# Kernel tuning notes

Hardware: AMD Instinct MI355X
Metric: run time of the kernel (lower is better)

The kernel has to match this reference:

```python
"""One inference step of a hybrid Griffin/Hawk-style decoder trunk (DEPTH layers) for two request groups that share the same weights.

Per layer (pre-norm, plain residual):
  h = x + W_o( sigmoid(g_lru) * (LRU_branch @ W_lru_out) + sigmoid(g_attn) * (ATTN_branch @ W_attn_out) )
  out = h + (relu(rmsnorm(h) @ W_up))^2 @ W_down
where rmsnorm(x) @ W_in is ONE combined projection whose columns are split into
[lru x-branch | lru gelu gate | q | k | v | merge gate lru | merge gate attn].
  LRU branch : width-4 causal depthwise conv -> RG-LRU (block-diagonal gates, scan over positions) -> * gelu(gate)
  ATTN branch: sliding-window (WINDOW past keys + self) GQA with ALiBi and learned per-head sinks,
               computed in banded 128-query blocks; the 16 meta tokens are global keys (always visible, no ALiBi penalty).
A final RMSNorm follows the stack. 16 learned meta tokens are prepended to prompt sequences (dropped from y_prompt).

Inputs:
  x_prompt (BATCH, SEQ, D_MODEL); x_sample (DEC_BATCH, DEC_SEQ, D_MODEL)
  cache_meta_k / cache_meta_v (DEPTH, DEC_BATCH, N_META, N_KV_HEADS, HEAD_DIM)
  cache_win_k / cache_win_v   (DEPTH, DEC_BATCH, CW, N_KV_HEADS, HEAD_DIM), CW = min(WINDOW, PAST_LEN),
                              rows at positions PAST_LEN-CW .. PAST_LEN-1
  state_conv (DEPTH, DEC_BATCH, CONV_W-1, LRU_WIDTH); state_h (DEPTH, DEC_BATCH, LRU_WIDTH)
  weights (leading DEPTH axis except meta_tokens (N_META, D_MODEL) and final_norm_g (D_MODEL,)).
Returns tuple:
  y_prompt (BATCH, SEQ, D_MODEL), y_sample (DEC_BATCH, DEC_SEQ, D_MODEL),
  meta_k_prompt, meta_v_prompt (DEPTH, BATCH, N_META, N_KV_HEADS, HEAD_DIM),
  win_k_prompt, win_v_prompt   (DEPTH, BATCH, CW, N_KV_HEADS, HEAD_DIM),
  conv_prompt (DEPTH, BATCH, CONV_W-1, LRU_WIDTH), h_prompt (DEPTH, BATCH, LRU_WIDTH),
  win_k_sample, win_v_sample   (DEPTH, DEC_BATCH, CW, N_KV_HEADS, HEAD_DIM),
  conv_sample (DEPTH, DEC_BATCH, CONV_W-1, LRU_WIDTH), h_sample (DEPTH, DEC_BATCH, LRU_WIDTH)
"""
import functools
import jax, jax.numpy as jnp
from jax import lax

D_MODEL = 2048
BATCH = 1
SEQ = 16384
DEPTH = 1
DEC_BATCH = 128
DEC_SEQ = 1
PAST_LEN = 16384

N_META = 16
LRU_WIDTH = 1024
N_LRU_BLOCKS = 8
LRU_BLOCK = LRU_WIDTH // N_LRU_BLOCKS
CONV_W = 4
LRU_C = 8.0
N_HEADS = 16
N_KV_HEADS = 4
HEAD_DIM = 64
GROUP = N_HEADS // N_KV_HEADS
ATTN_WIDTH = N_HEADS * HEAD_DIM
KV_WIDTH = N_KV_HEADS * HEAD_DIM
WINDOW = 128
BLOCK = 128
D_FF = 4 * D_MODEL
EPS = 1e-6
NEG_INF = -1e30
SPLIT_IDX = (LRU_WIDTH, 2 * LRU_WIDTH, 2 * LRU_WIDTH + ATTN_WIDTH, 2 * LRU_WIDTH + ATTN_WIDTH + KV_WIDTH, 2 * LRU_WIDTH + ATTN_WIDTH + 2 * KV_WIDTH, 2 * LRU_WIDTH + ATTN_WIDTH + 2 * KV_WIDTH + D_MODEL)
IN_WIDTH = SPLIT_IDX[-1] + D_MODEL


def rms_norm(x, g):
    xf = x.astype(jnp.float32)
    y = xf * lax.rsqrt(jnp.mean(xf * xf, axis=-1, keepdims=True) + EPS) * g.astype(jnp.float32)
    return y.astype(x.dtype)


def alibi_slopes():
    return 2.0 ** (-8.0 * jnp.arange(1, N_HEADS + 1, dtype=jnp.float32) / N_HEADS)


def sink_attention(q, k, v, dist, valid, sinks):
    qf = q.astype(jnp.float32) * (HEAD_DIM ** -0.5)
    s = jnp.einsum('...qhgd,...khd->...hgqk', qf, k.astype(jnp.float32))
    slopes = alibi_slopes().reshape(N_KV_HEADS, GROUP, 1, 1)
    s = jnp.where(valid, s - slopes * dist, NEG_INF)
    sink = sinks.astype(jnp.float32).reshape(N_KV_HEADS, GROUP, 1, 1)
    m = jnp.maximum(jnp.max(s, axis=-1, keepdims=True), sink)
    e = jnp.exp(s - m)
    p = e / (jnp.sum(e, axis=-1, keepdims=True) + jnp.exp(sink - m))
    o = jnp.einsum('...hgqk,...khd->...qhgd', p, v.astype(jnp.float32))
    return o.astype(q.dtype)


def prompt_attention(q, k, v, sinks, cache_len):
    B, T = q.shape[0], q.shape[1]
    pad = (-T) % BLOCK
    Tp = T + pad
    nb = Tp // BLOCK
    qb = jnp.pad(q, ((0, 0), (pad, 0), (0, 0), (0, 0), (0, 0))).reshape(B, nb, BLOCK, N_KV_HEADS, GROUP, HEAD_DIM)

    def band(a):
        ext = jnp.pad(a, ((0, 0), (pad + BLOCK, 0), (0, 0), (0, 0)))
        prev = ext[:, :Tp].reshape(B, nb, BLOCK, N_KV_HEADS, HEAD_DIM)
        cur = ext[:, BLOCK:].reshape(B, nb, BLOCK, N_KV_HEADS, HEAD_DIM)
        meta = jnp.broadcast_to(a[:, None, :N_META], (B, nb, N_META, N_KV_HEADS, HEAD_DIM))
        return jnp.concatenate([meta, prev, cur], axis=2)

    kb, vb = band(k), band(v)
    r = jnp.arange(BLOCK)[:, None]
    c = jnp.arange(2 * BLOCK)[None, :]
    blk = jnp.arange(nb)[:, None, None]
    q_pos = blk * BLOCK + r[None] - pad
    k_pos = (blk - 1) * BLOCK + c[None] - pad
    d = q_pos - k_pos
    band_valid = (d >= 0) & (d <= WINDOW) & (k_pos >= N_META)
    meta_valid = q_pos >= jnp.arange(N_META)
    valid = jnp.concatenate([meta_valid, band_valid], axis=-1)[:, None, None]
    dist = jnp.concatenate([jnp.zeros((BLOCK, N_META), jnp.int32), r + BLOCK - c], axis=-1).astype(jnp.float32)
    o = sink_attention(qb, kb, vb, dist, valid, sinks)
    o = o.reshape(B, Tp, ATTN_WIDTH)[:, pad:]
    return o, (k[:, :N_META], v[:, :N_META], k[:, T - cache_len:], v[:, T - cache_len:])


def sample_attention(q, k, v, meta_k, meta_v, win_k, win_v, sinks):
    B, S = q.shape[0], q.shape[1]
    Lb = win_k.shape[1]
    kw = jnp.concatenate([win_k.astype(k.dtype), k], axis=1)
    vw = jnp.concatenate([win_v.astype(v.dtype), v], axis=1)
    kc = jnp.concatenate([meta_k.astype(k.dtype), kw], axis=1)
    vc = jnp.concatenate([meta_v.astype(v.dtype), vw], axis=1)
    i = jnp.arange(S)[:, None]
    j = jnp.arange(Lb + S)[None, :]
    d = i + Lb - j
    k_pos = PAST_LEN - Lb + j
    band_valid = (d >= 0) & (d <= WINDOW) & (k_pos >= N_META)
    valid = jnp.concatenate([jnp.ones((S, N_META), bool), band_valid], axis=-1)
    dist = jnp.concatenate([jnp.zeros((S, N_META), jnp.int32), d], axis=-1).astype(jnp.float32)
    o = sink_attention(q, kc, vc, dist, valid, sinks).reshape(B, S, ATTN_WIDTH)
    return o, (kw[:, -Lb:], vw[:, -Lb:])


def causal_conv(x_ext, w, b):
    L = x_ext.shape[1] - (CONV_W - 1)
    y = x_ext[:, 0:L] * w[0]
    for t in range(1, CONV_W):
        y = y + x_ext[:, t:t + L] * w[t]
    return y + b


def block_diag(x, w, b):
    B, L = x.shape[0], x.shape[1]
    y = jnp.einsum('blni,nij->blnj', x.reshape(B, L, N_LRU_BLOCKS, LRU_BLOCK), w)
    return y.reshape(B, L, LRU_WIDTH) + b


def rg_lru(xc, h0, w_gx, b_gx, w_ga, b_ga, a_param):
    gate_x = jax.nn.sigmoid(block_diag(xc, w_gx, b_gx)).astype(jnp.float32)
    gate_a = jax.nn.sigmoid(block_diag(xc, w_ga, b_ga)).astype(jnp.float32)
    log_a = -LRU_C * gate_a * jax.nn.softplus(-a_param.astype(jnp.float32))
    a = jnp.exp(log_a)
    b = jnp.sqrt(-jnp.expm1(2.0 * log_a)) * gate_x * xc.astype(jnp.float32)

    def step(h, ab):
        a_t, b_t = ab
        h = a_t * h + b_t
        return h, h

    h_last, hs = lax.scan(step, h0.astype(jnp.float32), (jnp.swapaxes(a, 0, 1), jnp.swapaxes(b, 0, 1)))
    return jnp.swapaxes(hs, 0, 1).astype(xc.dtype), h_last.astype(h0.dtype)


def trunk_layer(x, conv_prev, h0, attend, norm1_g, w_in, conv_w, conv_b, w_gate_x, b_gate_x, w_gate_a, b_gate_a,
                lru_a_param, w_lru_out, w_attn_out, w_o, norm2_g, w_mlp_up, w_mlp_down):
    B, L = x.shape[0], x.shape[1]
    xn = rms_norm(x, norm1_g)
    proj = xn @ w_in
    xb, yb, q, k, v, g_lru, g_attn = jnp.split(proj, SPLIT_IDX, axis=-1)
    x_ext = jnp.concatenate([conv_prev.astype(xb.dtype), xb], axis=1)
    xc = causal_conv(x_ext, conv_w, conv_b)
    hs, h_last = rg_lru(xc, h0, w_gate_x, b_gate_x, w_gate_a, b_gate_a, lru_a_param)
    lru_out = jax.nn.gelu(yb) * hs
    q = q.reshape(B, L, N_KV_HEADS, GROUP, HEAD_DIM)
    k = k.reshape(B, L, N_KV_HEADS, HEAD_DIM)
    v = v.reshape(B, L, N_KV_HEADS, HEAD_DIM)
    attn_out, attn_state = attend(q, k, v)
    merged = jax.nn.sigmoid(g_lru) * (lru_out @ w_lru_out) + jax.nn.sigmoid(g_attn) * (attn_out @ w_attn_out)
    h = x + merged @ w_o
    u = jnp.square(jax.nn.relu(rms_norm(h, norm2_g) @ w_mlp_up))
    out = h + u @ w_mlp_down
    return out, x_ext[:, -(CONV_W - 1):], h_last, attn_state


def setup_inputs(seed: int = 0) -> dict:
    key = jax.random.key(seed)
    ks = jax.random.split(key, 32)
    cw = min(WINDOW, PAST_LEN)

    def nrm(k, shape, scale):
        return jax.random.normal(k, shape, jnp.float32) * scale

    u = jax.random.uniform(ks[14], (DEPTH, LRU_WIDTH), jnp.float32, 0.9, 0.999)
    s = u ** (1.0 / LRU_C)
    lru_a_param = jnp.log(s) - jnp.log1p(-s)
    return {
        "x_prompt": nrm(ks[0], (BATCH, SEQ, D_MODEL), 1.0),
        "x_sample": nrm(ks[1], (DEC_BATCH, DEC_SEQ, D_MODEL), 1.0),
        "cache_meta_k": nrm(ks[2], (DEPTH, DEC_BATCH, N_META, N_KV_HEADS, HEAD_DIM), 1.0),
        "cache_meta_v": nrm(ks[3], (DEPTH, DEC_BATCH, N_META, N_KV_HEADS, HEAD_DIM), 1.0),
        "cache_win_k": nrm(ks[4], (DEPTH, DEC_BATCH, cw, N_KV_HEADS, HEAD_DIM), 1.0),
        "cache_win_v": nrm(ks[5], (DEPTH, DEC_BATCH, cw, N_KV_HEADS, HEAD_DIM), 1.0),
        "state_conv": nrm(ks[6], (DEPTH, DEC_BATCH, CONV_W - 1, LRU_WIDTH), 1.0),
        "state_h": nrm(ks[7], (DEPTH, DEC_BATCH, LRU_WIDTH), 0.5),
        "meta_tokens": nrm(ks[8], (N_META, D_MODEL), 1.0),
        "norm1_g": 1.0 + nrm(ks[9], (DEPTH, D_MODEL), 0.02),
        "w_in": nrm(ks[10], (DEPTH, D_MODEL, IN_WIDTH), D_MODEL ** -0.5),
        "conv_w": nrm(ks[11], (DEPTH, CONV_W, LRU_WIDTH), CONV_W ** -0.5),
        "conv_b": nrm(ks[12], (DEPTH, LRU_WIDTH), 0.02),
        "w_gate_x": nrm(ks[13], (DEPTH, N_LRU_BLOCKS, LRU_BLOCK, LRU_BLOCK), LRU_BLOCK ** -0.5),
        "b_gate_x": nrm(ks[15], (DEPTH, LRU_WIDTH), 0.02),
        "w_gate_a": nrm(ks[16], (DEPTH, N_LRU_BLOCKS, LRU_BLOCK, LRU_BLOCK), LRU_BLOCK ** -0.5),
        "b_gate_a": nrm(ks[17], (DEPTH, LRU_WIDTH), 0.02),
        "lru_a_param": lru_a_param,
        "attn_sinks": nrm(ks[18], (DEPTH, N_HEADS), 0.5),
        "w_lru_out": nrm(ks[19], (DEPTH, LRU_WIDTH, D_MODEL), LRU_WIDTH ** -0.5),
        "w_attn_out": nrm(ks[20], (DEPTH, ATTN_WIDTH, D_MODEL), ATTN_WIDTH ** -0.5),
        "w_o": nrm(ks[21], (DEPTH, D_MODEL, D_MODEL), D_MODEL ** -0.5),
        "norm2_g": 1.0 + nrm(ks[22], (DEPTH, D_MODEL), 0.02),
        "w_mlp_up": nrm(ks[23], (DEPTH, D_MODEL, D_FF), D_MODEL ** -0.5),
        "w_mlp_down": nrm(ks[24], (DEPTH, D_FF, D_MODEL), D_FF ** -0.5),
        "final_norm_g": 1.0 + nrm(ks[25], (D_MODEL,), 0.02),
    }


def reference(x_prompt, x_sample, cache_meta_k, cache_meta_v, cache_win_k, cache_win_v, state_conv, state_h,
              meta_tokens, norm1_g, w_in, conv_w, conv_b, w_gate_x, b_gate_x, w_gate_a, b_gate_a, lru_a_param,
              attn_sinks, w_lru_out, w_attn_out, w_o, norm2_g, w_mlp_up, w_mlp_down, final_norm_g):
    B = x_prompt.shape[0]
    cw = min(WINDOW, PAST_LEN)
    xp = jnp.concatenate([jnp.broadcast_to(meta_tokens.astype(x_prompt.dtype)[None], (B, N_META, D_MODEL)), x_prompt], axis=1)
    xs = x_sample
    p_mk, p_mv, p_wk, p_wv, p_conv, p_h = [], [], [], [], [], []
    s_wk, s_wv, s_conv, s_h = [], [], [], []
    for l in range(DEPTH):
        lp = (norm1_g[l], w_in[l], conv_w[l], conv_b[l], w_gate_x[l], b_gate_x[l], w_gate_a[l], b_gate_a[l],
              lru_a_param[l], w_lru_out[l], w_attn_out[l], w_o[l], norm2_g[l], w_mlp_up[l], w_mlp_down[l])
        attend_p = functools.partial(prompt_attention, sinks=attn_sinks[l], cache_len=cw)
        conv0 = jnp.zeros((B, CONV_W - 1, LRU_WIDTH), xp.dtype)
        h0 = jnp.zeros((B, LRU_WIDTH), state_h.dtype)
        xp, conv_p, h_p, (mk, mv, wk, wv) = trunk_layer(xp, conv0, h0, attend_p, *lp)
        p_mk.append(mk)
        p_mv.append(mv)
        p_wk.append(wk)
        p_wv.append(wv)
        p_conv.append(conv_p)
        p_h.append(h_p)
        attend_s = functools.partial(sample_attention, meta_k=cache_meta_k[l], meta_v=cache_meta_v[l],
                                     win_k=cache_win_k[l], win_v=cache_win_v[l], sinks=attn_sinks[l])
        xs, conv_s, h_s, (wk_s, wv_s) = trunk_layer(xs, state_conv[l], state_h[l], attend_s, *lp)
        s_wk.append(wk_s)
        s_wv.append(wv_s)
        s_conv.append(conv_s)
        s_h.append(h_s)
    y_prompt = rms_norm(xp, final_norm_g)[:, N_META:]
    y_sample = rms_norm(xs, final_norm_g)
    return (y_prompt, y_sample, jnp.stack(p_mk), jnp.stack(p_mv), jnp.stack(p_wk), jnp.stack(p_wv), jnp.stack(p_conv), jnp.stack(p_h), jnp.stack(s_wk), jnp.stack(s_wv), jnp.stack(s_conv), jnp.stack(s_h))
```

## Files before the change

kernel.hip:

```cpp
#include <hip/hip_runtime.h>
#include <hip/hip_cooperative_groups.h>
#include <cstdio>
#include <cstdint>
namespace cg = cooperative_groups;

#ifndef MK_N_LAUNCHES
#define MK_N_LAUNCHES 1
#endif
constexpr int N_PHASES = 9;

namespace pg8 {
#define PG8_LAS __attribute__((address_space(3)))
typedef unsigned short bf16_t;
typedef short bf16x8 __attribute__((ext_vector_type(8)));
typedef float f32x4 __attribute__((ext_vector_type(4)));
typedef unsigned u32x4 __attribute__((ext_vector_type(4)));
constexpr int BM = 256, BK = 64, HALF = 128, HTB = HALF * BK * 2, STAGE_BYTES = 8 * HTB, NXCD = 8, WGM = 8;

__host__ __device__ __forceinline__ int lds_byte(int r, int c) { const int st = (r >> 4) * 2 + (c >> 5), rr = r & 15, cc = c & 31, ob = rr * 64 + cc * 2; return st * 1024 + (ob ^ (((ob >> 9) & 1) << 5)); }
__host__ __device__ __forceinline__ void stage_rc(int b, int& R, int& C) { const int st = b / 1024, sb = b % 1024, swz = sb ^ (((sb >> 9) & 1) << 5); R = (st >> 1) * 16 + swz / 64; C = (st & 1) * 32 + (swz % 64) / 2; }
__host__ __device__ __forceinline__ int perm32(int rho) { const int n = rho >> 4, i = rho & 15; return 8 * (i >> 2) + 4 * n + (i & 3); }

struct Unit { int pm, pn, kind; };
struct Gemm { const bf16_t* A; const bf16_t* Bt; int M, N, K; };

struct StaticOrder {
    int nM, nN, nwg, G, c;
    __host__ __device__ void init(int M, int N, int G_, int c_) { nM = M / BM; nN = N / BM; nwg = nM * nN; G = G_; c = c_; }
    __host__ __device__ bool next(int i, Unit& u) const {
        const long L = (long)i * G + c; if (L >= nwg) return false;
        int wgid = (int)L; { const int q = nwg / NXCD, r = nwg % NXCD, xcd = wgid % NXCD, off = wgid / NXCD; wgid = (xcd < r ? xcd * (q + 1) : r * (q + 1) + (xcd - r) * q) + off; }
        const int nig = WGM * nN, gid = wgid / nig, fm = gid * WGM, gsz = (nM - fm) < WGM ? (nM - fm) : WGM;
        u.pm = fm + ((wgid % nig) % gsz); u.pn = (wgid % nig) / gsz; u.kind = 0; return true;
    }
    __device__ __forceinline__ const char* a_tile(const Gemm& g, const Unit& u, size_t tstep) const { return (const char*)g.A + (size_t)u.pm * tstep; }
    __device__ __forceinline__ const char* b_tile(const Gemm& g, const Unit& u, size_t tstep) const { return (const char*)g.Bt + (size_t)u.pn * tstep; }
    __device__ __forceinline__ void a_ready(const Unit&) const {}
    __device__ __forceinline__ void done(const Unit&) const {}
};
struct ProjOrder : StaticOrder {
    int n1, vtile;
    __host__ __device__ bool next(int i, Unit& u) const {
        const long L = (long)i * G + c; if (L < nwg) return StaticOrder::next(i, u);
        if (L >= nwg + n1) return false;
        u.pm = 0; u.pn = (int)(L - nwg); u.kind = 1; return true;
    }
    __device__ __forceinline__ const char* a_tile(const Gemm& g, const Unit& u, size_t tstep) const { return u.kind ? (const char*)g.Bt + (size_t)vtile * tstep : (const char*)g.A + (size_t)u.pm * tstep; }
    __device__ __forceinline__ const char* b_tile(const Gemm& g, const Unit& u, size_t tstep) const { return u.kind ? (const char*)g.A + (size_t)u.pn * tstep : (const char*)g.Bt + (size_t)u.pn * tstep; }
};

typedef float f32x2_t __attribute__((ext_vector_type(2))); typedef __bf16 bf16x2_t __attribute__((ext_vector_type(2)));
__device__ __forceinline__ unsigned cvt_pk_bf16(float lo, float hi) { f32x2_t v = {lo, hi}; bf16x2_t b = __builtin_convertvector(v, bf16x2_t); return __builtin_bit_cast(unsigned, b); }
__device__ __forceinline__ float bf_lo(unsigned w) { return __uint_as_float(w << 16); }
__device__ __forceinline__ float bf_hi(unsigned w) { return __uint_as_float(w & 0xffff0000u); }
__device__ __forceinline__ float sigmoidf_(float x) { return __builtin_amdgcn_rcpf(1.0f + __builtin_amdgcn_exp2f(-1.4426950408889634f * x)); }

struct EpiProj {
    static constexpr bool PERM = true;
    bf16_t* O0; int ldc0; bf16_t* O1; int ldc1;
    __device__ __forceinline__ void operator()(const f32x4 (&acc)[2][2][4][2], const Unit& u, int wr, int wc, int fr, int fq) const {
        bf16_t* O = u.kind ? O1 : O0; const int ldc = u.kind ? ldc1 : ldc0;
        const int row0 = u.pm * BM + wr * 64 + fr; const int col0 = u.pn * BM + wc * 32 + 8 * fq;
#pragma unroll
        for (int ai = 0; ai < 2; ++ai)
#pragma unroll
            for (int m = 0; m < 4; ++m) { bf16_t* rowp = O + (size_t)(row0 + ai * HALF + m * 16) * ldc + col0;
#pragma unroll
                for (int bj = 0; bj < 2; ++bj) { const f32x4 v0 = acc[ai][bj][m][0], v1 = acc[ai][bj][m][1];
                    u32x4 w; w.x = cvt_pk_bf16(v0[0], v0[1]); w.y = cvt_pk_bf16(v0[2], v0[3]); w.z = cvt_pk_bf16(v1[0], v1[1]); w.w = cvt_pk_bf16(v1[2], v1[3]);
                    *(u32x4*)(rowp + bj * HALF) = w; } }
    }
};
struct BigBuf { float* main; float* tail;
    __device__ __forceinline__ float* tile(int pm) const { return pm < 64 ? main + (size_t)pm * 256 * 2048 : tail; } };
struct BigBufC { const float* main; const float* tail;
    __device__ __forceinline__ const float* tile(int pm) const { return pm < 64 ? main + (size_t)pm * 256 * 2048 : tail; } };

struct EpiGateF32 {
    static constexpr bool PERM = true;
    BigBuf T; const bf16_t* gate; int gld;
    __device__ __forceinline__ void operator()(const f32x4 (&acc)[2][2][4][2], const Unit& u, int wr, int wc, int fr, int fq) const {
        const int rl0 = wr * 64 + fr; const int col0 = u.pn * BM + wc * 32 + 8 * fq; float* tb = T.tile(u.pm);
#pragma unroll
        for (int ai = 0; ai < 2; ++ai)
#pragma unroll
            for (int m = 0; m < 4; ++m) { const int rl = rl0 + ai * HALF + m * 16; const bf16_t* gp = gate + (size_t)(u.pm * BM + rl) * gld + col0; float* tp = tb + (size_t)rl * 2048 + col0;
#pragma unroll
                for (int bj = 0; bj < 2; ++bj) { const u32x4 g = *(const u32x4*)(gp + bj * HALF); const f32x4 v0 = acc[ai][bj][m][0], v1 = acc[ai][bj][m][1];
                    f32x4 o0, o1;
                    o0[0] = sigmoidf_(bf_lo(g.x)) * v0[0]; o0[1] = sigmoidf_(bf_hi(g.x)) * v0[1]; o0[2] = sigmoidf_(bf_lo(g.y)) * v0[2]; o0[3] = sigmoidf_(bf_hi(g.y)) * v0[3];
                    o1[0] = sigmoidf_(bf_lo(g.z)) * v1[0]; o1[1] = sigmoidf_(bf_hi(g.z)) * v1[1]; o1[2] = sigmoidf_(bf_lo(g.w)) * v1[2]; o1[3] = sigmoidf_(bf_hi(g.w)) * v1[3];
                    *(f32x4*)(tp + bj * HALF) = o0; *(f32x4*)(tp + bj * HALF + 4) = o1; }
                asm volatile("" ::: "memory"); }
    }
};
struct EpiMerge {
    static constexpr bool PERM = true;
    BigBufC T; const bf16_t* gate; int gld; bf16_t* O;
    __device__ __forceinline__ void operator()(const f32x4 (&acc)[2][2][4][2], const Unit& u, int wr, int wc, int fr, int fq) const {
        const int rl0 = wr * 64 + fr; const int col0 = u.pn * BM + wc * 32 + 8 * fq; const float* tb = T.tile(u.pm);
#pragma unroll
        for (int ai = 0; ai < 2; ++ai)
#pragma unroll
            for (int m = 0; m < 4; ++m) { const int rl = rl0 + ai * HALF + m * 16; const size_t grow = (size_t)(u.pm * BM + rl);
                const bf16_t* gp = gate + grow * gld + col0; const float* tp = tb + (size_t)rl * 2048 + col0; bf16_t* op = O + grow * 2048 + col0;
#pragma unroll
                for (int bj = 0; bj < 2; ++bj) { const u32x4 g = *(const u32x4*)(gp + bj * HALF); const f32x4 t0 = *(const f32x4*)(tp + bj * HALF), t1 = *(const f32x4*)(tp + bj * HALF + 4);
                    const f32x4 v0 = acc[ai][bj][m][0], v1 = acc[ai][bj][m][1];
                    f32x4 o0, o1;
                    o0[0] = sigmoidf_(bf_lo(g.x)) * v0[0] + t0[0]; o0[1] = sigmoidf_(bf_hi(g.x)) * v0[1] + t0[1]; o0[2] = sigmoidf_(bf_lo(g.y)) * v0[2] + t0[2]; o0[3] = sigmoidf_(bf_hi(g.y)) * v0[3] + t0[3];
                    o1[0] = sigmoidf_(bf_lo(g.z)) * v1[0] + t1[0]; o1[1] = sigmoidf_(bf_hi(g.z)) * v1[1] + t1[1]; o1[2] = sigmoidf_(bf_lo(g.w)) * v1[2] + t1[2]; o1[3] = sigmoidf_(bf_hi(g.w)) * v1[3] + t1[3];
                    u32x4 w; w.x = cvt_pk_bf16(o0[0], o0[1]); w.y = cvt_pk_bf16(o0[2], o0[3]); w.z = cvt_pk_bf16(o1[0], o1[1]); w.w = cvt_pk_bf16(o1[2], o1[3]);
                    *(u32x4*)(op + bj * HALF) = w; }
                asm volatile("" ::: "memory"); }
    }
};
struct EpiResid {
    static constexpr bool PERM = true;
    BigBufC X; BigBuf Hh; bf16_t* HB; float* ss;
    __device__ __forceinline__ void operator()(const f32x4 (&acc)[2][2][4][2], const Unit& u, int wr, int wc, int fr, int fq) const {
        const int rl0 = wr * 64 + fr; const int col0 = u.pn * BM + wc * 32 + 8 * fq; const float* xb = X.tile(u.pm); float* hb_ = Hh.tile(u.pm);
#pragma unroll
        for (int ai = 0; ai < 2; ++ai)
#pragma unroll
            for (int m = 0; m < 4; ++m) { const int rl = rl0 + ai * HALF + m * 16; const size_t grow = (size_t)(u.pm * BM + rl);
                const float* xp = xb + (size_t)rl * 2048 + col0; float* hp = hb_ + (size_t)rl * 2048 + col0; bf16_t* op = HB + grow * 2048 + col0; float q = 0.f;
#pragma unroll
                for (int bj = 0; bj < 2; ++bj) { const f32x4 x0 = *(const f32x4*)(xp + bj * HALF), x1 = *(const f32x4*)(xp + bj * HALF + 4);
                    const f32x4 o0 = acc[ai][bj][m][0] + x0, o1 = acc[ai][bj][m][1] + x1;
                    q += (o0[0] * o0[0] + o0[1] * o0[1]) + (o0[2] * o0[2] + o0[3] * o0[3]) + (o1[0] * o1[0] + o1[1] * o1[1]) + (o1[2] * o1[2] + o1[3] * o1[3]);
                    *(f32x4*)(hp + bj * HALF) = o0; *(f32x4*)(hp + bj * HALF + 4) = o1;
                    u32x4 w; w.x = cvt_pk_bf16(o0[0], o0[1]); w.y = cvt_pk_bf16(o0[2], o0[3]); w.z = cvt_pk_bf16(o1[0], o1[1]); w.w = cvt_pk_bf16(o1[2], o1[3]);
                    *(u32x4*)(op + bj * HALF) = w; }
                q += __shfl_xor(q, 16); q += __shfl_xor(q, 32);
                if (fq == 0) atomicAdd(ss + grow, q);
                asm volatile("" ::: "memory"); }
    }
};
struct EpiUp {
    static constexpr bool PERM = true;
    const float* ss; bf16_t* O;
    __device__ __forceinline__ void operator()(const f32x4 (&acc)[2][2][4][2], const Unit& u, int wr, int wc, int fr, int fq) const {
        const int row0 = u.pm * BM + wr * 64 + fr; const int col0 = u.pn * BM + wc * 32 + 8 * fq;
        float rs[2][4];
#pragma unroll
        for (int ai = 0; ai < 2; ++ai)
#pragma unroll
            for (int m = 0; m < 4; ++m) rs[ai][m] = __builtin_amdgcn_rsqf(ss[row0 + ai * HALF + m * 16] * (1.0f / 2048.0f) + 1e-6f);
#pragma unroll
        for (int ai = 0; ai < 2; ++ai)
#pragma unroll
            for (int m = 0; m < 4; ++m) { bf16_t* rowp = O + (size_t)(row0 + ai * HALF + m * 16) * 8192 + col0; const float r = rs[ai][m];
#pragma unroll
                for (int bj = 0; bj < 2; ++bj) { f32x4 v0 = acc[ai][bj][m][0] * r, v1 = acc[ai][bj][m][1] * r;
#pragma unroll
                    for (int j = 0; j < 4; ++j) { const float a = fmaxf(v0[j], 0.f), b = fmaxf(v1[j], 0.f); v0[j] = a * a; v1[j] = b * b; }
                    u32x4 w; w.x = cvt_pk_bf16(v0[0], v0[1]); w.y = cvt_pk_bf16(v0[2], v0[3]); w.z = cvt_pk_bf16(v1[0], v1[1]); w.w = cvt_pk_bf16(v1[2], v1[3]);
                    *(u32x4*)(rowp + bj * HALF) = w; } }
    }
};
struct EpiDown {
    static constexpr bool PERM = true;
    BigBuf Hh;
    __device__ __forceinline__ void operator()(const f32x4 (&acc)[2][2][4][2], const Unit& u, int wr, int wc, int fr, int fq) const {
        const int rl0 = wr * 64 + fr; const int col0 = u.pn * BM + wc * 32 + 8 * fq; float* hb_ = Hh.tile(u.pm);
#pragma unroll
        for (int ai = 0; ai < 2; ++ai)
#pragma unroll
            for (int m = 0; m < 4; ++m) { const int rl = rl0 + ai * HALF + m * 16; float* hp = hb_ + (size_t)rl * 2048 + col0;
#pragma unroll
                for (int bj = 0; bj < 2; ++bj) { const f32x4 x0 = *(const f32x4*)(hp + bj * HALF), x1 = *(const f32x4*)(hp + bj * HALF + 4);
                    *(f32x4*)(hp + bj * HALF) = acc[ai][bj][m][0] + x0; *(f32x4*)(hp + bj * HALF + 4) = acc[ai][bj][m][1] + x1; }
                asm volatile("" ::: "memory"); }
    }
};

template <class Epi, class Sched, bool ALIGN_EPI = false, bool SP2 = false>
__device__ __forceinline__ void gemm_phase(PG8_LAS unsigned char* lds, const Gemm g, const Sched& S, const Epi& E) {
    const int tid = threadIdx.x, wid = __builtin_amdgcn_readfirstlane(tid >> 6), lane = tid & 63, wr = wid >> 2, wc = wid & 3, fr = lane & 15, fq = lane >> 4;
    const int K = g.K, nt = K / BK;
    unsigned voffA[2], voffB[2];
#pragma unroll
    for (int i = 0; i < 2; ++i) { int R, C; stage_rc(tid * 16 + i * 8192, R, C); const int Rb = Epi::PERM ? ((R & ~31) + perm32(R & 31)) : R;
        voffA[i] = (unsigned)(R * K + C) * 2u; voffB[i] = (unsigned)(Rb * K + C) * 2u; }
    const size_t kstep = (size_t)(BK * 2);
    const size_t hstep = (size_t)HALF * K * 2;
    const size_t tstep = 2 * hstep;
    const unsigned ldsw = (unsigned)wid * 1024u;
    const int aoff = lds_byte(wr * 64 + fr, fq * 8), boff = lds_byte(wc * 32 + fr, fq * 8);
#define PG8_SA(b, h) (((b) * 2 + (h)) * HTB)
#define PG8_SB(b, h) ((4 + (b) * 2 + (h)) * HTB)
#define PG8_STAGE(bufoff, gbase, voff) do { _Pragma("unroll") for (int _i = 0; _i < 2; ++_i) \
        __builtin_amdgcn_global_load_lds((const unsigned*)((const char*)(gbase) + (voff)[_i]), (PG8_LAS unsigned*)(lds + (bufoff) + ldsw + _i * 8192), 16, 0, 0); } while (0)
#define PG8_LDA(dst, b, h) do { _Pragma("unroll") for (int m = 0; m < 4; ++m) _Pragma("unroll") for (int k = 0; k < 2; ++k) dst[m][k] = *(const PG8_LAS bf16x8*)(lds + PG8_SA(b, h) + aoff + m * 2048 + k * 1024); } while (0)
#define PG8_LDB(dst, b, h) do { _Pragma("unroll") for (int n = 0; n < 2; ++n) _Pragma("unroll") for (int k = 0; k < 2; ++k) dst[n][k] = *(const PG8_LAS bf16x8*)(lds + PG8_SB(b, h) + boff + n * 2048 + k * 1024); } while (0)
#define PG8_MMA(ai, bj, At, Bt) do { __builtin_amdgcn_s_setprio(1); _Pragma("unroll") for (int m = 0; m < 4; ++m) _Pragma("unroll") for (int n = 0; n < 2; ++n) _Pragma("unroll") for (int k = 0; k < 2; ++k) \
        acc[ai][bj][m][n] = __builtin_amdgcn_mfma_f32_16x16x32_bf16(Bt[n][k], At[m][k], acc[ai][bj][m][n], 0, 0, 0); __builtin_amdgcn_s_setprio(0); } while (0)
#define PG8_WAIT_V(n) asm volatile("s_waitcnt vmcnt(" #n ")" ::: "memory")
#define PG8_WAIT_L(n) asm volatile("s_waitcnt lgkmcnt(" #n ")" ::: "memory")
#define PG8_BAR __builtin_amdgcn_s_barrier()
#define PG8_SCHED __builtin_amdgcn_sched_barrier(0)
    Unit cur, nxt; int ui = 0;
    if (!S.next(0, cur)) return;
    f32x4 acc[2][2][4][2];
#pragma unroll
    for (int a = 0; a < 2; ++a)
#pragma unroll
        for (int b = 0; b < 2; ++b)
#pragma unroll
            for (int m = 0; m < 4; ++m)
#pragma unroll
                for (int n = 0; n < 2; ++n) acc[a][b][m][n] = (f32x4){0.f, 0.f, 0.f, 0.f};
    bf16x8 At[4][2], B0[2][2], B1[2][2];
    const char* cA = S.a_tile(g, cur, tstep); const char* cB = S.b_tile(g, cur, tstep);
    S.a_ready(cur);
    if constexpr (SP2) {
        PG8_STAGE(PG8_SB(0, 0), cB, voffB); PG8_STAGE(PG8_SB(0, 1), cB + hstep, voffB); PG8_STAGE(PG8_SA(0, 0), cA, voffA); PG8_STAGE(PG8_SA(0, 1), cA + hstep, voffA);
        if (wr == 1) PG8_BAR;
        PG8_WAIT_V(2); PG8_BAR;
        PG8_STAGE(PG8_SB(1, 0), cB + kstep, voffB); PG8_STAGE(PG8_SA(1, 0), cA + kstep, voffA); PG8_STAGE(PG8_SB(1, 1), cB + hstep + kstep, voffB);
        PG8_WAIT_V(6); PG8_BAR;
    } else {
        PG8_STAGE(PG8_SB(0, 0), cB, voffB); PG8_STAGE(PG8_SA(0, 0), cA, voffA); PG8_STAGE(PG8_SB(0, 1), cB + hstep, voffB); PG8_STAGE(PG8_SA(0, 1), cA + hstep, voffA);
        if (wr == 1) PG8_BAR;
        PG8_WAIT_V(4); PG8_BAR;
        PG8_STAGE(PG8_SB(1, 0), cB + kstep, voffB); PG8_STAGE(PG8_SA(1, 0), cA + kstep, voffA); PG8_STAGE(PG8_SB(1, 1), cB + hstep + kstep, voffB);
        PG8_WAIT_V(6); PG8_BAR;
    }
    for (;;) {
        const bool has_next = S.next(ui + 1, nxt);
        const char* nA = has_next ? S.a_tile(g, nxt, tstep) : cA; const char* nB = has_next ? S.b_tile(g, nxt, tstep) : cB;
        for (int t = 0; t < nt; t += 2) {
            const bool last = (t == nt - 2);
            const char* a1 = cA + (size_t)(t + 1) * kstep;
            const char* a2 = last ? nA : cA + (size_t)(t + 2) * kstep; const char* b2 = last ? nB : cB + (size_t)(t + 2) * kstep;
            const char* a3 = a2 + kstep; const char* b3 = b2 + kstep;
            if (last && has_next) S.a_ready(nxt);
            if constexpr (SP2) {
            PG8_LDB(B0, 0, 0); PG8_LDB(B1, 0, 1); PG8_SCHED; PG8_LDA(At, 0, 0); PG8_STAGE(PG8_SA(1, 1), a1 + hstep, voffA);
            PG8_WAIT_V(8); PG8_WAIT_L(0); PG8_BAR; PG8_MMA(0, 0, At, B0); PG8_MMA(0, 1, At, B1); PG8_BAR; PG8_SCHED;
            PG8_LDA(At, 0, 1); PG8_STAGE(PG8_SB(0, 0), b2, voffB); PG8_STAGE(PG8_SB(0, 1), b2 + hstep, voffB); PG8_STAGE(PG8_SA(0, 0), a2, voffA);
            PG8_WAIT_V(8); PG8_WAIT_L(0); PG8_BAR; PG8_MMA(1, 0, At, B0); PG8_MMA(1, 1, At, B1); PG8_BAR; PG8_SCHED;
            PG8_LDB(B0, 1, 0); PG8_LDB(B1, 1, 1); PG8_SCHED; PG8_LDA(At, 1, 0); PG8_STAGE(PG8_SA(0, 1), a2 + hstep, voffA);
            PG8_WAIT_V(8); PG8_WAIT_L(0); PG8_BAR; PG8_MMA(0, 0, At, B0); PG8_MMA(0, 1, At, B1); PG8_BAR; PG8_SCHED;
            PG8_LDA(At, 1, 1); PG8_STAGE(PG8_SB(1, 0), b3, voffB); PG8_STAGE(PG8_SB(1, 1), b3 + hstep, voffB); PG8_STAGE(PG8_SA(1, 0), a3, voffA);
            PG8_WAIT_V(8); PG8_WAIT_L(0); PG8_BAR; PG8_MMA(1, 0, At, B0); PG8_MMA(1, 1, At, B1); PG8_BAR; PG8_SCHED;
            } else {
            PG8_LDB(B0, 0, 0); PG8_SCHED; PG8_LDA(At, 0, 0); PG8_STAGE(PG8_SA(1, 1), a1 + hstep, voffA);
            PG8_WAIT_L(8); PG8_BAR; PG8_WAIT_L(0); PG8_MMA(0, 0, At, B0); PG8_BAR; PG8_SCHED;
            PG8_LDB(B1, 0, 1); PG8_STAGE(PG8_SB(0, 0), b2, voffB);
            PG8_BAR; PG8_WAIT_L(0); PG8_MMA(0, 1, At, B1); PG8_BAR;
            PG8_LDA(At, 0, 1); PG8_STAGE(PG8_SA(0, 0), a2, voffA);
            PG8_BAR; PG8_WAIT_L(0); PG8_MMA(1, 0, At, B0); PG8_BAR; PG8_SCHED;
            PG8_STAGE(PG8_SB(0, 1), b2 + hstep, voffB);
            PG8_WAIT_V(6); PG8_BAR; PG8_MMA(1, 1, At, B1); PG8_BAR;
            PG8_LDB(B0, 1, 0); PG8_SCHED; PG8_LDA(At, 1, 0); PG8_STAGE(PG8_SA(0, 1), a2 + hstep, voffA);
            PG8_WAIT_L(8); PG8_BAR; PG8_WAIT_L(0); PG8_MMA(0, 0, At, B0); PG8_BAR; PG8_SCHED;
            PG8_LDB(B1, 1, 1); PG8_STAGE(PG8_SB(1, 0), b3, voffB);
            PG8_BAR; PG8_WAIT_L(0); PG8_MMA(0, 1, At, B1); PG8_BAR;
            PG8_LDA(At, 1, 1); PG8_STAGE(PG8_SA(1, 0), a3, voffA);
            PG8_BAR; PG8_WAIT_L(0); PG8_MMA(1, 0, At, B0); PG8_BAR; PG8_SCHED;
            PG8_STAGE(PG8_SB(1, 1), b3 + hstep, voffB);
            PG8_WAIT_V(6); PG8_BAR; PG8_MMA(1, 1, At, B1); PG8_BAR;
            }
        }
        if constexpr (ALIGN_EPI) { if (wr == 0) PG8_BAR; }
        E(acc, cur, wr, wc, fr, fq); S.done(cur);
        if (!has_next) break;
#pragma unroll
        for (int a = 0; a < 2; ++a)
#pragma unroll
            for (int b = 0; b < 2; ++b)
#pragma unroll
                for (int m = 0; m < 4; ++m)
#pragma unroll
                    for (int n = 0; n < 2; ++n) acc[a][b][m][n] = (f32x4){0.f, 0.f, 0.f, 0.f};
        cur = nxt; cA = nA; cB = nB; ++ui;
        if constexpr (ALIGN_EPI) { if (wr == 1) PG8_BAR; }
    }
    PG8_WAIT_V(0);
    if constexpr (!ALIGN_EPI) { if (wr == 0) PG8_BAR; }
    PG8_BAR;
#undef PG8_SA
#undef PG8_SB
#undef PG8_STAGE
#undef PG8_LDA
#undef PG8_LDB
#undef PG8_MMA
#undef PG8_WAIT_V
#undef PG8_WAIT_L
#undef PG8_BAR
#undef PG8_SCHED
}
}

typedef unsigned short bf16;
typedef float f32x4 __attribute__((ext_vector_type(4)));
typedef float f32x16 __attribute__((ext_vector_type(16)));
typedef short bf16x8 __attribute__((ext_vector_type(8)));
typedef unsigned u32x4 __attribute__((ext_vector_type(4)));
typedef unsigned u32x2 __attribute__((ext_vector_type(2)));
#define LAS __attribute__((address_space(3)))
#define DI __device__ __forceinline__

constexpr int DM = 2048, TX = 16384, NMETA = 16, NSAMP = 128, MROWS = 16640;
constexpr int ROW_SAMP = 16384, ROW_META = 16512, ROW_PAD = 16528;
constexpr int LRUW = 1024, INW = 7680, DFF = 8192, NWAVES = 8;
constexpr int C_XB = 0, C_YB = 1024, C_Q = 2048, C_K = 3072, C_V = 3328, C_GL = 3584, C_GA = 5632;
constexpr float RMS_EPS = 1e-6f, LOG2E = 1.4426950408889634f;
constexpr size_t O_Y = 0, O_YS = 33554432, O_MK = 33816576, O_MV = 33820672, O_WK = 33824768, O_WV = 33857536, O_CONV = 33890304, O_H = 33893376,
                 O_WKS = 33894400, O_WVS = 38088704, O_CONVS = 42283008, O_HS = 42676224, O_END = 42807296;
constexpr size_t MiB = 1u << 20;
constexpr size_t WS_WO = 1 * MiB, WS_WUP = 9 * MiB, WS_WDN = 41 * MiB, WS_WLRU = 73 * MiB, WS_WATT = 77 * MiB, WS_WG = 81 * MiB;
constexpr size_t WS_PROJ = 82 * MiB;
constexpr size_t WS_U = 82 * MiB;
constexpr size_t WS_B = 342 * MiB;
constexpr size_t WS_LRUO = WS_B, WS_ATTO = WS_B + (size_t)MROWS * 1024 * 2;
constexpr size_t WS_C = 407 * MiB;
constexpr size_t WS_WIN = WS_C, WS_VT = WS_C + 30 * MiB;
constexpr size_t WS_TAILF = 472 * MiB, WS_XTAIL = 474 * MiB, WS_AGG = 476 * MiB, WS_SS = 479 * MiB, WS_END = 480 * MiB;
constexpr int NCHUNK_SEQ = 257;
constexpr int LDS_BYTES = 147456;

struct Args { const float* in[26]; float* out; unsigned char* ws; int ph_lo, ph_hi; };

DI float bf2f(bf16 x) { return __uint_as_float((unsigned)x << 16); }
DI float bflo(unsigned w) { return __uint_as_float(w << 16); }
DI float bfhi(unsigned w) { return __uint_as_float(w & 0xffff0000u); }
DI unsigned pk2(float lo, float hi) { return pg8::cvt_pk_bf16(lo, hi); }
DI float wave_sum(float v) {
#pragma unroll
    for (int o = 1; o < 64; o <<= 1) v += __shfl_xor(v, o);
    return v;
}
DI float wave_max(float v) {
#pragma unroll
    for (int o = 1; o < 64; o <<= 1) v = fmaxf(v, __shfl_xor(v, o));
    return v;
}
DI float sigm(float x) { return __builtin_amdgcn_rcpf(1.0f + __builtin_amdgcn_exp2f(-LOG2E * x)); }
DI float gelu_tanh(float x) {
    const float y = 0.7978845608028654f * (x + 0.044715f * x * x * x);
    return x * sigm(2.0f * y);
}
DI float neg_expm1(float x) {
    if (x > -0.125f) { float p = 1.0f / 720.0f; p = p * x + 1.0f / 120.0f; p = p * x + 1.0f / 24.0f; p = p * x + 1.0f / 6.0f; p = p * x + 0.5f; p = p * x + 1.0f; return -(p * x); }
    return 1.0f - __builtin_amdgcn_exp2f(LOG2E * x);
}

DI void p0_transpose_item(const float* W, int K, int N, bf16* WT, int row_off, const float* kscale, LAS float* scr, int item, int lane) {
    const int nblk = N / 32, kb = item / nblk, nb = item % nblk, k0 = 64 * kb, n0 = 32 * nb;
#pragma unroll 8
    for (int i = 0; i < 32; ++i) { const int kk = 2 * i + (lane >> 5); float v = W[(size_t)(k0 + kk) * N + n0 + (lane & 31)]; if (kscale) v *= kscale[k0 + kk]; scr[kk * 33 + (lane & 31)] = v; }
    asm volatile("s_waitcnt lgkmcnt(0)" ::: "memory");
    const int c = lane & 7;
#pragma unroll
    for (int j = 0; j < 4; ++j) { const int n = (lane >> 3) + 8 * j; const LAS float* s = scr + (8 * c) * 33 + n;
        u32x4 o; o.x = pk2(s[0 * 33], s[1 * 33]); o.y = pk2(s[2 * 33], s[3 * 33]); o.z = pk2(s[4 * 33], s[5 * 33]); o.w = pk2(s[6 * 33], s[7 * 33]);
        *(u32x4*)(WT + (size_t)(row_off + n0 + n) * K + k0 + 8 * c) = o; }
    asm volatile("s_waitcnt lgkmcnt(0)" ::: "memory");
}
DI void p0_norm_row(const float* xrow, const float* g, bf16* orow, float* xcopy, int lane) {
    f32x4 v[8]; float s = 0.f;
#pragma unroll
    for (int j = 0; j < 8; ++j) { v[j] = xrow ? *((const f32x4*)xrow + lane + 64 * j) : (f32x4){0.f, 0.f, 0.f, 0.f}; s += (v[j].x * v[j].x + v[j].y * v[j].y) + (v[j].z * v[j].z + v[j].w * v[j].w); }
    if (xcopy) {
#pragma unroll
        for (int j = 0; j < 8; ++j) *((f32x4*)xcopy + lane + 64 * j) = v[j]; }
    const float r = __builtin_amdgcn_rsqf(wave_sum(s) * (1.0f / DM) + RMS_EPS);
#pragma unroll
    for (int j = 0; j < 8; ++j) { const f32x4 gg = *((const f32x4*)g + lane + 64 * j); const f32x4 o = v[j] * r * gg;
        u32x2 w; w.x = pk2(o.x, o.y); w.y = pk2(o.z, o.w); *((u32x2*)orow + lane + 64 * j) = w; }
}

DI int crow(int r, int hi) { return (r & 3) + 8 * (r >> 2) + 4 * hi; }
constexpr int KS_STRIDE = 144, VT_STRIDE = 584, ATT_KS = 0, ATT_VT = 288 * KS_STRIDE  , ATT_LDS = ATT_VT + 64 * VT_STRIDE;
DI void attn_unit(LAS unsigned char* lds, const bf16* proj, const bf16* Vt, bf16* atto, const float* sinks, int qb, int g) {
    const int tid = threadIdx.x, lane = tid & 63, r32 = lane & 31, hi = lane >> 5; const int wave = __builtin_amdgcn_readfirstlane(tid >> 6);
    const int tok0 = 128 * (qb - 1);
    for (int i = tid; i < 288 * 8; i += 512) {
        const int kk = i >> 3, ch = i & 7; u32x4 v = (u32x4){0u, 0u, 0u, 0u};
        if (kk < 272) { int row = (kk < 256) ? tok0 + kk : ROW_META + (kk - 256); if (row < 0) row = 0;
            v = *(const u32x4*)(proj + (size_t)row * INW + C_K + g * 64 + ch * 8); }
        *(LAS u32x4*)(lds + ATT_KS + kk * KS_STRIDE + ch * 16) = v;
    }
    for (int i = tid; i < 64 * 36; i += 512) {
        const int d = i / 36, kc = i - d * 36; u32x4 v = (u32x4){0u, 0u, 0u, 0u};
        if (kc < 34) { const int row = (kc < 32) ? tok0 + 8 * kc : ROW_META + 8 * (kc - 32);
            if (row >= 0) v = *(const u32x4*)(Vt + (size_t)(g * 64 + d) * MROWS + row); }
        LAS u32x2* dst = (LAS u32x2*)(lds + ATT_VT + d * VT_STRIDE + kc * 16);
        dst[0] = (u32x2){v.x, v.y}; dst[1] = (u32x2){v.z, v.w};
    }
    __syncthreads();
    constexpr float C1 = 0.125f * LOG2E;
#pragma unroll 1
    for (int tsk = wave; tsk < 16; tsk += 8) {
        const int hh = tsk & 3, sl = tsk >> 2, h = 4 * g + hh;
        const float sl2 = __builtin_amdgcn_exp2f(-0.5f * (float)(h + 1)) * LOG2E;
        const float sink2 = sinks[h] * LOG2E;
        const int tok = 128 * qb + 32 * sl + r32;
        bf16x8 qf[4];
#pragma unroll
        for (int ks = 0; ks < 4; ++ks) qf[ks] = *(const bf16x8*)(proj + (size_t)tok * INW + C_Q + h * 64 + 16 * ks + 8 * hi);
        f32x16 S[6];
#pragma unroll
        for (int t = 0; t < 6; ++t) {
            const int base = (t < 5) ? 32 * (sl + t) : 256;
            f32x16 a = {};
#pragma unroll
            for (int ks = 0; ks < 4; ++ks) { const bf16x8 kf = *(const LAS bf16x8*)(lds + ATT_KS + (base + r32) * KS_STRIDE + (16 * ks + 8 * hi) * 2);
                a = __builtin_amdgcn_mfma_f32_32x32x16_bf16(kf, qf[ks], a, 0, 0, 0); }
            S[t] = a; __builtin_amdgcn_sched_barrier(0);
        }
        int rb = r32 - 4 * hi; asm volatile("" : "+v"(rb));
        const float negb = -sl2 * (float)rb;
        float mx = sink2;
#pragma unroll
        for (int t = 0; t < 6; ++t) {
            const bool tile_dead = (t < 5) && (qb == 0) && (sl + t < 4);
#pragma unroll
            for (int r = 0; r < 16; ++r) {
                const int cc = (r & 3) + 8 * (r >> 2);
                float v; bool ok;
                if (t < 5) { v = fmaf(S[t][r], C1, fmaf(-sl2, (float)(128 - 32 * t - cc), negb));
                             ok = !tile_dead && (t != 0 || rb <= cc) && (t != 4 || cc <= rb); }
                else { v = S[t][r] * C1; ok = (r < 8); }
                v = ok ? v : -1e30f; S[t][r] = v; mx = fmaxf(mx, v);
            }
        }
        mx = fmaxf(mx, __shfl_xor(mx, 32));
        float sum = 0.f;
#pragma unroll
        for (int t = 0; t < 6; ++t)
#pragma unroll
            for (int r = 0; r < 16; ++r) { const float e = __builtin_amdgcn_exp2f(S[t][r] - mx); S[t][r] = e; sum += e; }
        sum += __shfl_xor(sum, 32);
        const float inv = 1.0f / (sum + __builtin_amdgcn_exp2f(sink2 - mx));
        f32x16 O[2]; O[0] = (f32x16){}; O[1] = (f32x16){};
#pragma unroll
        for (int t = 0; t < 6; ++t) {
            const int base = (t < 5) ? 32 * (sl + t) : 256;
#pragma unroll
            for (int ks = 0; ks < 2; ++ks) {
                u32x4 pw; pw.x = pk2(S[t][8 * ks + 0] * inv, S[t][8 * ks + 1] * inv); pw.y = pk2(S[t][8 * ks + 2] * inv, S[t][8 * ks + 3] * inv);
                pw.z = pk2(S[t][8 * ks + 4] * inv, S[t][8 * ks + 5] * inv); pw.w = pk2(S[t][8 * ks + 6] * inv, S[t][8 * ks + 7] * inv);
                const bf16x8 pb = __builtin_bit_cast(bf16x8, pw);
#pragma unroll
                for (int dt = 0; dt < 2; ++dt) {
                    const LAS unsigned char* vp = lds + ATT_VT + (r32 + 32 * dt) * VT_STRIDE + (base + 16 * ks + 4 * hi) * 2;
                    const u32x2 v0 = *(const LAS u32x2*)vp, v1 = *(const LAS u32x2*)(vp + 16);
                    const u32x4 vw = (u32x4){v0.x, v0.y, v1.x, v1.y};
                    O[dt] = __builtin_amdgcn_mfma_f32_32x32x16_bf16(__builtin_bit_cast(bf16x8, vw), pb, O[dt], 0, 0, 0);
                }
                __builtin_amdgcn_sched_barrier(0);
            }
        }
        bf16* op = atto + (size_t)tok * 1024 + h * 64;
#pragma unroll
        for (int dt = 0; dt < 2; ++dt)
#pragma unroll
            for (int gq = 0; gq < 4; ++gq) { u32x2 w; w.x = pk2(O[dt][4 * gq + 0], O[dt][4 * gq + 1]); w.y = pk2(O[dt][4 * gq + 2], O[dt][4 * gq + 3]);
                *(u32x2*)(op + 32 * dt + 8 * gq + 4 * hi) = w; }
    }
    __syncthreads();
}

constexpr int SA_HALF = 24576, SA_SC = 1024, SA_RED = 4096;
DI void sample_attn_item(LAS unsigned char* lds, const bf16* proj, const float* cmk, const float* cmv, const float* cwk, const float* cwv, const float* sinks,
                         bf16* atto, float* out_wk, float* out_wv, int b, int gp) {
    const int tid = threadIdx.x, th = tid & 255, lane = tid & 63; const int half = __builtin_amdgcn_readfirstlane(tid >> 8);
    const int g = 2 * gp + half;
    LAS unsigned char* hl = lds + half * SA_HALF;
    LAS float* qs = (LAS float*)hl; LAS float* sc = (LAS float*)(hl + SA_SC); LAS float* red = (LAS float*)(hl + SA_RED);
    const size_t row = (size_t)(ROW_SAMP + b);
    { const int hh = th >> 6, d = th & 63; qs[hh * 64 + d] = bf2f(proj[row * INW + C_Q + (4 * g + hh) * 64 + d]); }
    __syncthreads();
    const int d4 = th & 15, jg = th >> 4;
    float sl[4];
#pragma unroll
    for (int hh = 0; hh < 4; ++hh) sl[hh] = __builtin_amdgcn_exp2f(-0.5f * (float)(4 * g + hh + 1));
    {
        f32x4 kv[9];
#pragma unroll
        for (int m = 0; m < 9; ++m) { const int j = jg + 16 * m;
            const float* kp = (j < 16) ? cmk + ((size_t)(b * 16 + j) * 4 + g) * 64 : cwk + ((size_t)(b * 128 + (j - 16)) * 4 + g) * 64;
            kv[m] = *((const f32x4*)kp + d4); }
        f32x4 qv[4];
#pragma unroll
        for (int hh = 0; hh < 4; ++hh) qv[hh] = *(const LAS f32x4*)(qs + hh * 64 + 4 * d4);
#pragma unroll
        for (int m = 0; m < 9; ++m) { const int j = jg + 16 * m;
            if (j >= 17) *((f32x4*)(out_wk + ((size_t)(b * 128 + (j - 17)) * 4 + g) * 64) + d4) = kv[m];
            const float dist = (j < 16) ? 0.f : (float)(144 - j);
#pragma unroll
            for (int hh = 0; hh < 4; ++hh) { float sdot = qv[hh].x * kv[m].x + qv[hh].y * kv[m].y + qv[hh].z * kv[m].z + qv[hh].w * kv[m].w;
                sdot += __shfl_xor(sdot, 1); sdot += __shfl_xor(sdot, 2); sdot += __shfl_xor(sdot, 4); sdot += __shfl_xor(sdot, 8);
                if (d4 == 0) sc[hh * 160 + j] = sdot * 0.125f - sl[hh] * dist; } }
        const u32x2 w = *((const u32x2*)(proj + row * INW + C_K + g * 64) + d4); const f32x4 kn = (f32x4){bflo(w.x), bfhi(w.x), bflo(w.y), bfhi(w.y)};
        if (th < 16) *((f32x4*)(out_wk + ((size_t)(b * 128 + 127) * 4 + g) * 64) + d4) = kn;
#pragma unroll
        for (int hh = 0; hh < 4; ++hh) { float sdot = qv[hh].x * kn.x + qv[hh].y * kn.y + qv[hh].z * kn.z + qv[hh].w * kn.w;
            sdot += __shfl_xor(sdot, 1); sdot += __shfl_xor(sdot, 2); sdot += __shfl_xor(sdot, 4); sdot += __shfl_xor(sdot, 8);
            if (th == 0) sc[hh * 160 + 144] = sdot * 0.125f; }
    }
    __syncthreads();
    {
        const int hh = th >> 6; const float sink = sinks[4 * g + hh];
        float v[3]; float mx = sink;
#pragma unroll
        for (int rr = 0; rr < 3; ++rr) { const int j = lane + 64 * rr; v[rr] = (j < 145) ? sc[hh * 160 + j] : -1e30f; mx = fmaxf(mx, v[rr]); }
        mx = wave_max(mx);
        float sum = 0.f;
#pragma unroll
        for (int rr = 0; rr < 3; ++rr) { v[rr] = __builtin_amdgcn_exp2f((v[rr] - mx) * LOG2E); sum += v[rr]; }
        sum = wave_sum(sum);
        const float inv = 1.0f / (sum + __builtin_amdgcn_exp2f((sink - mx) * LOG2E));
#pragma unroll
        for (int rr = 0; rr < 3; ++rr) { const int j = lane + 64 * rr; if (j < 145) sc[hh * 160 + j] = v[rr] * inv; }
    }
    __syncthreads();
    {
        f32x4 vv[9];
#pragma unroll
        for (int m = 0; m < 9; ++m) { const int j = jg + 16 * m;
            const float* vp = (j < 16) ? cmv + ((size_t)(b * 16 + j) * 4 + g) * 64 : cwv + ((size_t)(b * 128 + (j - 16)) * 4 + g) * 64;
            vv[m] = *((const f32x4*)vp + d4); }
        f32x4 o[4]; o[0] = o[1] = o[2] = o[3] = (f32x4){0.f, 0.f, 0.f, 0.f};
#pragma unroll
        for (int m = 0; m < 9; ++m) { const int j = jg + 16 * m;
            if (j >= 17) *((f32x4*)(out_wv + ((size_t)(b * 128 + (j - 17)) * 4 + g) * 64) + d4) = vv[m];
#pragma unroll
            for (int hh = 0; hh < 4; ++hh) o[hh] += vv[m] * sc[hh * 160 + j]; }
        if (th < 16) { const u32x2 w = *((const u32x2*)(proj + row * INW + C_V + g * 64) + d4); const f32x4 vn = (f32x4){bflo(w.x), bfhi(w.x), bflo(w.y), bfhi(w.y)};
            *((f32x4*)(out_wv + ((size_t)(b * 128 + 127) * 4 + g) * 64) + d4) = vn;
#pragma unroll
            for (int hh = 0; hh < 4; ++hh) o[hh] += vn * sc[hh * 160 + 144]; }
#pragma unroll
        for (int hh = 0; hh < 4; ++hh) *(LAS f32x4*)(red + (jg * 16 + d4) * 16 + hh * 4) = o[hh];
    }
    __syncthreads();
    { const int hh = th >> 6, d = th & 63; float acc = 0.f;
#pragma unroll
      for (int grp = 0; grp < 16; ++grp) acc += red[(grp * 16 + (d >> 2)) * 16 + hh * 4 + (d & 3)];
      atto[row * 1024 + (4 * g + hh) * 64 + d] = (bf16)(pk2(acc, 0.f) & 0xffffu); }
    __syncthreads();
}

constexpr int SK_KC = 512, SK_STRIDE = 1040, SK_BUF = 32 * SK_STRIDE;
template <class F> DI void skinny_task(LAS unsigned char* lds, const bf16* A, int lda, const bf16* Wt, int ldw, int n0, int k0, int klen, F epi) {
    const int tid = threadIdx.x, lane = tid & 63, l15 = lane & 15, kq = lane >> 4; const int wave = __builtin_amdgcn_readfirstlane(tid >> 6);
    typedef float f32x4v __attribute__((ext_vector_type(4)));
    const int wcol = tid >> 4, wpart = tid & 15;
    const bf16* wsrc = Wt + (size_t)(n0 + wcol) * ldw + k0 + wpart * 8;
    const bf16* asrc = A + (size_t)(16 * wave + l15) * lda + k0 + 8 * kq;
    const int nch = klen / SK_KC;
    u32x4 wreg[4];
#pragma unroll
    for (int i = 0; i < 4; ++i) wreg[i] = *(const u32x4*)(wsrc + i * 128);
#pragma unroll
    for (int i = 0; i < 4; ++i) *(LAS u32x4*)(lds + wcol * SK_STRIDE + (wpart + 16 * i) * 16) = wreg[i];
    __syncthreads();
    f32x4v acc0 = {0.f, 0.f, 0.f, 0.f}, acc1 = {0.f, 0.f, 0.f, 0.f};
#pragma unroll 1
    for (int c = 0; c < nch; ++c) {
        const bool more = (c + 1 < nch);
        if (more) {
#pragma unroll
            for (int i = 0; i < 4; ++i) wreg[i] = *(const u32x4*)(wsrc + (size_t)(c + 1) * SK_KC + i * 128); }
        bf16x8 af[16];
#pragma unroll
        for (int sI = 0; sI < 16; ++sI) af[sI] = *(const bf16x8*)(asrc + (size_t)c * SK_KC + 32 * sI);
        const LAS unsigned char* wb = lds + (c & 1) * SK_BUF;
#pragma unroll
        for (int sI = 0; sI < 16; ++sI) {
            const bf16x8 b0 = *(const LAS bf16x8*)(wb + l15 * SK_STRIDE + (32 * sI + 8 * kq) * 2);
            const bf16x8 b1 = *(const LAS bf16x8*)(wb + (16 + l15) * SK_STRIDE + (32 * sI + 8 * kq) * 2);
            acc0 = __builtin_amdgcn_mfma_f32_16x16x32_bf16(af[sI], b0, acc0, 0, 0, 0);
            acc1 = __builtin_amdgcn_mfma_f32_16x16x32_bf16(af[sI], b1, acc1, 0, 0, 0);
        }
        if (more) {
#pragma unroll
            for (int i = 0; i < 4; ++i) *(LAS u32x4*)(lds + ((c + 1) & 1) * SK_BUF + wcol * SK_STRIDE + (wpart + 16 * i) * 16) = wreg[i]; }
        __syncthreads();
    }
#pragma unroll
    for (int r = 0; r < 4; ++r) { const int row = 16 * wave + 4 * kq + r; epi(row, n0 + l15, acc0[r]); epi(row, n0 + 16 + l15, acc1[r]); }
}

constexpr int LRU_G = 0;
constexpr int LRU_XCB = 65536;
constexpr int LRU_COMP = 82944;
constexpr int LRU_CARRY = 87040;
constexpr int LRU_CARRY2 = 96256;
constexpr int LRU_LDS = 100352;
struct LruP { const bf16* proj; const bf16* wg; const float* conv_w; const float* conv_b; const float* bgx; const float* bga; const float* aparam;
              const float* state_conv; const float* state_h; float* agg; bf16* lruo; float* out_hs; };
template <int MODE>
DI void lru_unit(LAS unsigned char* lds, const LruP& P, int seqc  , int n, const LAS float* carry) {
    const int tid = threadIdx.x, lane = tid & 63; const int wave = __builtin_amdgcn_readfirstlane(tid >> 6);
    typedef float f32x2v __attribute__((ext_vector_type(2)));
    LAS float* G = (LAS float*)(lds + LRU_G); LAS float* XE = G; LAS f32x2v* COMP = (LAS f32x2v*)(lds + LRU_COMP);
    const int nrows = (MODE != 2 && seqc == 0) ? 16 : 64;
    const int row0 = (MODE == 2) ? ROW_SAMP + 64 * seqc : (seqc == 0 ? ROW_META : 64 * (seqc - 1));
    const int ch = tid & 127, cg = n * 128 + ch; const int seg = __builtin_amdgcn_readfirstlane(tid >> 7);
    const int r32 = lane & 31, hi = lane >> 5;
    bf16x8 bw[8];
    { const bf16* wp = P.wg + ((size_t)(n * 256 + 32 * wave + r32)) * 128 + 8 * hi;
#pragma unroll
      for (int ks = 0; ks < 8; ++ks) bw[ks] = *(const bf16x8*)(wp + 16 * ks); }
    float yv[16];
    if (MODE != 0) {
#pragma unroll
        for (int k = 0; k < 16; ++k) yv[k] = bf2f(P.proj[(size_t)(row0 + 16 * seg + k) * INW + C_YB + cg]); }
    if (MODE != 2) {
        for (int i = tid; i < 67 * 16; i += 512) { const int e = i >> 4, c8 = (i & 15) * 8; const int t = e - 3; u32x4 v = (u32x4){0u, 0u, 0u, 0u};
            if (t < nrows) { int row = -1;
                if (seqc == 0) { if (t >= 0) row = ROW_META + t; }
                else { const int tokn = 64 * (seqc - 1) + t; row = (tokn >= 0) ? tokn : ROW_META + 16 + tokn; }
                if (row >= 0) v = *(const u32x4*)(P.proj + (size_t)row * INW + C_XB + n * 128 + c8); }
            *(LAS f32x4*)(XE + e * 128 + c8) = (f32x4){bflo(v.x), bfhi(v.x), bflo(v.y), bfhi(v.y)};
            *(LAS f32x4*)(XE + e * 128 + c8 + 4) = (f32x4){bflo(v.z), bfhi(v.z), bflo(v.w), bfhi(v.w)}; }
        __syncthreads();
    }
    float xc[16];
    { const float w0 = P.conv_w[0 * LRUW + cg], w1 = P.conv_w[1 * LRUW + cg], w2 = P.conv_w[2 * LRUW + cg], w3 = P.conv_w[3 * LRUW + cg], cb = P.conv_b[cg];
      if (MODE != 2) {
          float x0 = XE[(16 * seg + 0) * 128 + ch], x1 = XE[(16 * seg + 1) * 128 + ch], x2 = XE[(16 * seg + 2) * 128 + ch];
#pragma unroll
          for (int k = 0; k < 16; ++k) { const float x3 = XE[(16 * seg + k + 3) * 128 + ch]; xc[k] = w0 * x0 + w1 * x1 + w2 * x2 + w3 * x3 + cb; x0 = x1; x1 = x2; x2 = x3; }
      } else {
#pragma unroll
          for (int k = 0; k < 16; ++k) { const int t = 16 * seg + k; const int b = 64 * seqc + t; const float* scp = P.state_conv + (size_t)b * 3 * LRUW + cg;
              xc[k] = w0 * scp[0] + w1 * scp[LRUW] + w2 * scp[2 * LRUW] + w3 * bf2f(P.proj[(size_t)(row0 + t) * INW + C_XB + cg]) + cb; }
      }
#pragma unroll
      for (int k = 0; k < 16; ++k) { const int t = 16 * seg + k; if (t >= nrows) xc[k] = 0.f;
          *(LAS bf16*)(lds + LRU_XCB + t * 272 + ch * 2) = (bf16)(pk2(xc[k], 0.f) & 0xffffu); } }
    __syncthreads();
    { f32x16 acc0 = {}, acc1 = {};
#pragma unroll
      for (int ks = 0; ks < 8; ++ks) {
          const bf16x8 a0 = *(const LAS bf16x8*)(lds + LRU_XCB + r32 * 272 + (16 * ks + 8 * hi) * 2);
          const bf16x8 a1 = *(const LAS bf16x8*)(lds + LRU_XCB + (r32 + 32) * 272 + (16 * ks + 8 * hi) * 2);
          acc0 = __builtin_amdgcn_mfma_f32_32x32x16_bf16(a0, bw[ks], acc0, 0, 0, 0);
          acc1 = __builtin_amdgcn_mfma_f32_32x32x16_bf16(a1, bw[ks], acc1, 0, 0, 0);
      }
      const int col = 32 * wave + r32;
      const float bias = (wave < 4) ? P.bgx[n * 128 + col] : P.bga[n * 128 + col - 128];
#pragma unroll
      for (int r = 0; r < 16; ++r) { const int t = crow(r, hi); G[t * 256 + col] = sigm(acc0[r] + bias); G[(t + 32) * 256 + col] = sigm(acc1[r] + bias); }
    }
    __syncthreads();
    float av[16], bv[16];
    { const float ap = P.aparam[cg]; const float ex = __expf(-ap);
      const float sp = (ex < 0.03f) ? ex * (1.0f - ex * (0.5f - ex * (0.333333333f - ex * (0.25f - ex * 0.2f)))) : logf(1.0f + ex);
#pragma unroll
      for (int k = 0; k < 16; ++k) { const int t = 16 * seg + k;
          const float gx = G[t * 256 + ch], ga = G[t * 256 + 128 + ch];
          const float loga = -8.0f * ga * sp; av[k] = __builtin_amdgcn_exp2f(LOG2E * loga); bv[k] = sqrtf(neg_expm1(2.0f * loga)) * gx * xc[k];
          if (MODE != 2 && t >= nrows) { av[k] = 1.f; bv[k] = 0.f; } } }
    if (MODE == 2) {
#pragma unroll
        for (int k = 0; k < 16; ++k) { const int t = 16 * seg + k; const int b = 64 * seqc + t;
            const float h = av[k] * P.state_h[(size_t)b * LRUW + cg] + bv[k]; P.out_hs[(size_t)b * LRUW + cg] = h;
            P.lruo[(size_t)(row0 + t) * 1024 + cg] = (bf16)(pk2(gelu_tanh(yv[k]) * h, 0.f) & 0xffffu); }
        __syncthreads();
        return;
    }
    { float p = 1.f, h = 0.f;
#pragma unroll
      for (int k = 0; k < 16; ++k) { h = av[k] * h + bv[k]; p *= av[k]; }
      COMP[seg * 128 + ch] = (f32x2v){p, h}; }
    __syncthreads();
    if (MODE == 0) {
        if (seg == 3) { float p = 1.f, h = 0.f;
#pragma unroll
            for (int sI = 0; sI < 4; ++sI) { const f32x2v c = COMP[sI * 128 + ch]; h = c.x * h + c.y; p *= c.x; }
            P.agg[((size_t)seqc * 2 + 0) * LRUW + cg] = p; P.agg[((size_t)seqc * 2 + 1) * LRUW + cg] = h; }
    } else {
        float h = carry[ch];
        for (int sI = 0; sI < seg; ++sI) { const f32x2v c = COMP[sI * 128 + ch]; h = c.x * h + c.y; }
#pragma unroll
        for (int k = 0; k < 16; ++k) { h = av[k] * h + bv[k];
            P.lruo[(size_t)(row0 + 16 * seg + k) * 1024 + cg] = (bf16)(pk2(gelu_tanh(yv[k]) * h, 0.f) & 0xffffu); }
    }
}

#define RLX_AGENT __ATOMIC_RELAXED, __HIP_MEMORY_SCOPE_AGENT
#define XB_TMO      128
#define XB_XCNT(j)  (256  + 64 * (j))
#define XB_XSUB(j)  (1280 + 64 * (j))
#define XB_XGEN(j)  (2304 + 64 * (j))
#define XB_TOP      3328
#define XB_TOPGEN   3392
#define XCD_BAR_WORDS 3456
#define XB_SPIN_CAP (1u << 18)
DI unsigned xb_ld(unsigned* p)              { return __hip_atomic_load(p, __ATOMIC_RELAXED, __HIP_MEMORY_SCOPE_AGENT); }
DI unsigned xb_add(unsigned* p, unsigned v) { return __hip_atomic_fetch_add(p, v, __ATOMIC_RELAXED, __HIP_MEMORY_SCOPE_AGENT); }
DI unsigned xb_xcc_id() { return (unsigned)__builtin_amdgcn_s_getreg((3 << 11) | 20) & 0xFu; }
#define XB_SPIN(cond, bar) do { unsigned _sp = 0; while (cond) { __builtin_amdgcn_s_sleep(1); \
    if ((++_sp & 255u) == 0u) { if (xb_ld(&(bar)[XB_TMO])) break; if (_sp > XB_SPIN_CAP) { atomicAdd(&(bar)[XB_TMO], 1u); break; } } } } while (0)
struct XcdBarrier { unsigned* bar; unsigned x; volatile LAS unsigned* st; };
DI XcdBarrier xcd_barrier_post(unsigned* bar, volatile LAS unsigned* st) {
    XcdBarrier b; b.bar = bar; b.x = xb_xcc_id(); b.st = st;
    if (threadIdx.x == 0) (void)xb_add(&bar[XB_XCNT(b.x)], 1u);
    return b;
}
DI void xcd_barrier_complete(unsigned* bar, unsigned x, unsigned& nloc, unsigned& nx) {
    const unsigned Gn = gridDim.x * gridDim.y * gridDim.z;
    unsigned sum, cnt, mine, sp = 0u;
    for (;;) {
        sum = 0u; cnt = 0u; mine = 0u;
#pragma unroll
        for (unsigned j = 0; j < 16; ++j) { const unsigned c = xb_ld(&bar[XB_XCNT(j)]); sum += c; cnt += (c > 0u) ? 1u : 0u; mine = (j == x) ? c : mine; }
        if (sum == Gn) break;
        __builtin_amdgcn_s_sleep(1);
        if ((++sp & 255u) == 0u) { if (xb_ld(&bar[XB_TMO])) break; if (sp > XB_SPIN_CAP) { atomicAdd(&bar[XB_TMO], 1u); break; } }
    }
    nloc = mine > 0u ? mine : 1u; nx = cnt > 0u ? cnt : 1u;
}
DI void xcd_barrier(const XcdBarrier& b) {
    asm volatile("s_waitcnt vmcnt(0)" ::: "memory");
    __syncthreads();
    if (threadIdx.x == 0) {
        unsigned* bar = b.bar;
        __builtin_amdgcn_s_waitcnt(0);
        unsigned nloc = b.st[0], nx = b.st[1];
        if (nloc == 0u) { xcd_barrier_complete(bar, b.x, nloc, nx); b.st[0] = nloc; b.st[1] = nx; }
        const unsigned old = xb_add(&bar[XB_XSUB(b.x)], 1u);
        const unsigned gen = old / nloc;
        if (old + 1u == (gen + 1u) * nloc) {
            __builtin_amdgcn_fence(__ATOMIC_RELEASE, "agent");
            asm volatile("s_waitcnt vmcnt(0)" ::: "memory");
            const unsigned og = xb_add(&bar[XB_TOP], 1u);
            const unsigned tg = og / nx;
            if (og + 1u == (tg + 1u) * nx) xb_add(&bar[XB_TOPGEN], 1u);
            else XB_SPIN(xb_ld(&bar[XB_TOPGEN]) == tg, bar);
            __builtin_amdgcn_fence(__ATOMIC_ACQUIRE, "agent");
            xb_add(&bar[XB_XGEN(b.x)], 1u);
            asm volatile("s_waitcnt vmcnt(0)" ::: "memory");
        } else {
            XB_SPIN(xb_ld(&bar[XB_XGEN(b.x)]) == gen, bar);
            __builtin_amdgcn_fence(__ATOMIC_ACQUIRE, "agent");
            asm volatile("s_waitcnt vmcnt(0)" ::: "memory");
        }
    }
    __syncthreads();
}
constexpr int MISC_OFF = 131072 + 320;
constexpr size_t WS_CTL = 0, CTL_ZERO_BYTES = 65536;
constexpr int CW_BAR = 4096;

typedef const Args __attribute__((address_space(4)))* KArgs;
#define KA() ({ KArgs p_ = (KArgs)__builtin_amdgcn_kernarg_segment_ptr(); asm volatile("" : "+s"(p_)); p_; })
__global__ void __launch_bounds__(NWAVES * 64, 2) griffin_fwd(Args args) {
    extern __shared__ __attribute__((aligned(16))) unsigned char lds_raw[];
    LAS unsigned char* lds = (LAS unsigned char*)lds_raw;
    const int tid = threadIdx.x, lane = tid & 63; const int wave = __builtin_amdgcn_readfirstlane(tid >> 6);
#define G ((int)gridDim.x)
#define bx ((int)blockIdx.x)
#define gw (bx * NWAVES + wave)
#define NGW (G * NWAVES)
#define ws (ka->ws)
#define out (ka->out)
#define x_prompt (ka->in[0])
#define x_sample (ka->in[1])
#define Wo_t ((bf16*)(ws + WS_WO))
#define Wup_t ((bf16*)(ws + WS_WUP))
#define Wdn_t ((bf16*)(ws + WS_WDN))
#define Wlru_t ((bf16*)(ws + WS_WLRU))
#define Watt_t ((bf16*)(ws + WS_WATT))
#define Wg_t ((bf16*)(ws + WS_WG))
#define Win_t ((bf16*)(ws + WS_WIN))
#define XN ((bf16*)(ws + WS_B))
#define PROJ ((bf16*)(ws + WS_PROJ))
#define VT ((bf16*)(ws + WS_VT))
#define LRUO ((bf16*)(ws + WS_LRUO))
#define ATTO ((bf16*)(ws + WS_ATTO))
#define MERGED ((bf16*)(ws + WS_C))
#define HB ((bf16*)(ws + WS_B))
#define UB ((bf16*)(ws + WS_U))
#define TAILF ((float*)(ws + WS_TAILF))
#define XTAIL ((float*)(ws + WS_XTAIL))
#define AGG ((float*)(ws + WS_AGG))
#define SS ((float*)(ws + WS_SS))
#define PART ((float*)(ws + WS_C))
    int lo, hi_ph; { const KArgs ka = KA(); lo = ka->ph_lo; hi_ph = ka->ph_hi; }
#if MK_N_LAUNCHES == 1 && !defined(ALL_CG_SYNC)
    if (tid < 32) ((LAS unsigned*)(lds + MISC_OFF))[tid] = 0u;
    __syncthreads();
    XcdBarrier xbar; { const KArgs ka = KA(); xbar = xcd_barrier_post((unsigned*)(ws + WS_CTL) + CW_BAR, (volatile LAS unsigned*)(lds + MISC_OFF) + 8); }
#endif
#ifndef DUP_PHASE
#define DUP_PHASE -1
#endif
#ifndef P2_PARTS
#define P2_PARTS 31
#endif
#ifndef PH_MASK
#define PH_MASK 0x1ff
#endif
#define IN(k) (((PH_MASK >> (k)) & 1) && lo <= (k) && (k) < hi_ph)
#if MK_N_LAUNCHES == 1
#if defined(ALL_CG_SYNC)
#define GRID_BAR(k) do { if (IN(k) && IN((k) + 1)) { cg::this_grid().sync(); } } while (0)
#else
#define GRID_BAR(k) do { if (IN(k) && IN((k) + 1)) { if ((k) == 0) cg::this_grid().sync(); else xcd_barrier(xbar); } } while (0)
#endif
#else
#define GRID_BAR(k) do { } while (0)
#endif

    if (IN(0)) {
        const KArgs ka = KA();
        LAS float* scr = (LAS float*)(lds + wave * 16384);
        constexpr int I_IN = 32 * 240, I_O = 32 * 64, I_UP = 32 * 256, I_DN = 128 * 64, I_L = 16 * 64, I_G = 128;
        constexpr int NITEMS = I_IN + I_O + I_UP + I_DN + 2 * I_L + I_G;
        for (int it = gw; it < NITEMS; it += NGW) {
            int r = it;
            if (r < I_IN) { p0_transpose_item(ka->in[10], DM, INW, Win_t, 0, nullptr, scr, r, lane); continue; } r -= I_IN;
            if (r < I_O) { p0_transpose_item(ka->in[21], DM, DM, Wo_t, 0, nullptr, scr, r, lane); continue; } r -= I_O;
            if (r < I_UP) { p0_transpose_item(ka->in[23], DM, DFF, Wup_t, 0, ka->in[22], scr, r, lane); continue; } r -= I_UP;
            if (r < I_DN) { p0_transpose_item(ka->in[24], DFF, DM, Wdn_t, 0, nullptr, scr, r, lane); continue; } r -= I_DN;
            if (r < I_L) { p0_transpose_item(ka->in[19], LRUW, DM, Wlru_t, 0, nullptr, scr, r, lane); continue; } r -= I_L;
            if (r < I_L) { p0_transpose_item(ka->in[20], LRUW, DM, Watt_t, 0, nullptr, scr, r, lane); continue; } r -= I_L;
            { const int nb = r >> 4, which = (r >> 3) & 1, sub = r & 7;
              p0_transpose_item((which ? ka->in[15] : ka->in[13]) + (size_t)nb * 128 * 128, 128, 128, Wg_t + (size_t)nb * 256 * 128, which * 128, nullptr, scr, sub, lane); }
        }
        for (int m = gw; m < MROWS; m += NGW) {
            const float* xr = (m < TX) ? x_prompt + (size_t)m * DM : (m < ROW_META) ? x_sample + (size_t)(m - ROW_SAMP) * DM : (m < ROW_PAD) ? ka->in[8] + (size_t)(m - ROW_META) * DM : nullptr;
            p0_norm_row(xr, ka->in[9], XN + (size_t)m * DM, (m >= TX) ? XTAIL + (size_t)(m - TX) * DM : nullptr, lane);
        }
        for (int i = bx * 512 + tid; i < MROWS; i += G * 512) SS[i] = 0.f;
    }
    GRID_BAR(0);

    if (IN(1)) {
        const KArgs ka = KA();
        pg8::Gemm g{XN, Win_t, MROWS, INW, DM};
        pg8::ProjOrder S; S.init(MROWS, INW, G, bx); S.n1 = MROWS / 256; S.vtile = C_V / 256;
        pg8::EpiProj E{PROJ, INW, VT, MROWS};
        pg8::gemm_phase<pg8::EpiProj, pg8::ProjOrder, true, true>(lds, g, S, E);
    }
    GRID_BAR(1);

    if (IN(2)) {
        const KArgs ka = KA();
        if (P2_PARTS & 1) for (int u = bx; u < 512; u += G) attn_unit(lds, PROJ, VT, ATTO, ka->in[18], u >> 2, u & 3);
        LruP LP{PROJ, Wg_t, ka->in[11], ka->in[12], ka->in[14], ka->in[16], ka->in[17], ka->in[6], ka->in[7], AGG, LRUO, out + O_HS};
        if (P2_PARTS & 2) for (int u = bx; u < NCHUNK_SEQ * 8; u += G) lru_unit<0>(lds, LP, u >> 3, u & 7, nullptr);
        if (P2_PARTS & 4) { const int u = bx - (G - 16); if (u >= 0) lru_unit<2>(lds, LP, u >> 3, u & 7, nullptr); }
        if (P2_PARTS & 8) for (int u = bx; u < 256; u += G) sample_attn_item(lds, PROJ, ka->in[2], ka->in[3], ka->in[4], ka->in[5], ka->in[18], ATTO, out + O_WKS, out + O_WVS, u >> 1, u & 1);
        const int gt = bx * 512 + tid, NT = G * 512;
        for (int i = gt; i < 16 * 256; i += NT) { const int r = i >> 8, c = i & 255; out[O_MK + i] = bf2f(PROJ[(size_t)(ROW_META + r) * INW + C_K + c]); out[O_MV + i] = bf2f(PROJ[(size_t)(ROW_META + r) * INW + C_V + c]); }
        for (int i = gt; i < 128 * 256; i += NT) { const int r = i >> 8, c = i & 255; out[O_WK + i] = bf2f(PROJ[(size_t)(TX - 128 + r) * INW + C_K + c]); out[O_WV + i] = bf2f(PROJ[(size_t)(TX - 128 + r) * INW + C_V + c]); }
        for (int i = gt; i < 3 * 1024; i += NT) { const int r = i >> 10, c = i & 1023; out[O_CONV + i] = bf2f(PROJ[(size_t)(TX - 3 + r) * INW + C_XB + c]); }
        for (int i = gt; i < 128 * 3 * 1024; i += NT) { const int b = i / 3072, r = (i / 1024) % 3, c = i & 1023;
            out[O_CONVS + i] = (r < 2) ? ka->in[6][((size_t)b * 3 + r + 1) * LRUW + c] : bf2f(PROJ[(size_t)(ROW_SAMP + b) * INW + C_XB + c]); }
        for (int i = gt; i < 128 * 128; i += NT) { const int row = ROW_META + (i >> 7), c8 = (i & 127) * 8;
            *(u32x4*)(ATTO + (size_t)row * 1024 + c8) = (u32x4){0u, 0u, 0u, 0u}; *(u32x4*)(LRUO + (size_t)row * 1024 + c8) = (u32x4){0u, 0u, 0u, 0u}; }
    }
    GRID_BAR(2);

    if (IN(3)) {
        const KArgs ka = KA();
        LruP LP{PROJ, Wg_t, ka->in[11], ka->in[12], ka->in[14], ka->in[16], ka->in[17], ka->in[6], ka->in[7], AGG, LRUO, out + O_HS};
        const int n = bx & 7, cb = bx >> 3, cstep = G >> 3;
        LAS float* carry = (LAS float*)(lds + LRU_CARRY2);
        {
            typedef float f32x2v __attribute__((ext_vector_type(2)));
            LAS f32x2v* RC = (LAS f32x2v*)(lds + LRU_CARRY);
            for (int task = tid; task < 9 * 128; task += 512) { const int rj = task >> 7, chn = task & 127;
                const int k0 = (rj == 0) ? 0 : cb + 1 + cstep * (rj - 1), k1 = (rj == 8) ? NCHUNK_SEQ : cb + 1 + cstep * rj;
                float p = 1.f, h = 0.f; const float* ap = AGG + (size_t)k0 * 2 * LRUW + n * 128 + chn;
                int k = k0;
                for (; k + 8 <= k1; k += 8) { float a8[8], b8[8];
#pragma unroll
                    for (int q = 0; q < 8; ++q) { a8[q] = ap[(size_t)(2 * q) * LRUW]; b8[q] = ap[(size_t)(2 * q + 1) * LRUW]; }
#pragma unroll
                    for (int q = 0; q < 8; ++q) { h = a8[q] * h + b8[q]; p *= a8[q]; }
                    ap += 16 * LRUW; }
                for (; k < k1; ++k) { const float a1 = ap[0], b1 = ap[LRUW]; h = a1 * h + b1; p *= a1; ap += 2 * LRUW; }
                RC[rj * 128 + chn] = (f32x2v){p, h}; }
            __syncthreads();
            if (tid < 128) { float h = 0.f;
#pragma unroll
                for (int rj = 0; rj < 9; ++rj) { const f32x2v c = RC[rj * 128 + tid]; h = c.x * h + c.y; if (rj < 8) carry[rj * 128 + tid] = h; }
                if (cb == 0) out[O_H + n * 128 + tid] = h; }
        }
        { int slot = 0; for (int c = cb; c < 256; c += cstep, ++slot) lru_unit<1>(lds, LP, c + 1, n, carry + slot * 128); }
        for (int t = bx; t < 64; t += G)
            skinny_task(lds, ATTO + (size_t)ROW_SAMP * 1024, 1024, Watt_t, 1024, 32 * t, 0, 1024, [&](int row, int col, float v) {
                TAILF[(size_t)row * DM + col] = sigm(bf2f(PROJ[(size_t)(ROW_SAMP + row) * INW + C_GA + col])) * v; });
        pg8::Gemm g{ATTO, Watt_t, TX, DM, 1024}; pg8::StaticOrder S; S.init(TX, DM, G, bx);
        pg8::EpiGateF32 E{pg8::BigBuf{out + O_Y, TAILF}, PROJ + C_GA, INW};
        pg8::gemm_phase<pg8::EpiGateF32, pg8::StaticOrder, true, true>(lds, g, S, E);
    }
    GRID_BAR(3);

    if (IN(4)) {
        const KArgs ka = KA();
        for (int t = bx; t < 64; t += G)
            skinny_task(lds, LRUO + (size_t)ROW_SAMP * 1024, 1024, Wlru_t, 1024, 32 * t, 0, 1024, [&](int row, int col, float v) {
                const float o = sigm(bf2f(PROJ[(size_t)(ROW_SAMP + row) * INW + C_GL + col])) * v + TAILF[(size_t)row * DM + col];
                MERGED[(size_t)(ROW_SAMP + row) * DM + col] = (bf16)(pk2(o, 0.f) & 0xffffu); });
        pg8::Gemm g{LRUO, Wlru_t, TX, DM, 1024}; pg8::StaticOrder S; S.init(TX, DM, G, bx);
        pg8::EpiMerge E{pg8::BigBufC{out + O_Y, TAILF}, PROJ + C_GL, INW, MERGED};
        pg8::gemm_phase<pg8::EpiMerge, pg8::StaticOrder, true, true>(lds, g, S, E);
    }
    GRID_BAR(4);

    if (IN(5)) {
        const KArgs ka = KA();
        for (int t = bx; t < 64; t += G)
            skinny_task(lds, MERGED + (size_t)ROW_SAMP * DM, DM, Wo_t, DM, 32 * t, 0, DM, [&](int row, int col, float v) {
                const float h = XTAIL[(size_t)row * DM + col] + v;
                TAILF[(size_t)row * DM + col] = h; HB[(size_t)(ROW_SAMP + row) * DM + col] = (bf16)(pk2(h, 0.f) & 0xffffu);
                float q = h * h; q += __shfl_xor(q, 1); q += __shfl_xor(q, 2); q += __shfl_xor(q, 4); q += __shfl_xor(q, 8);
                if ((threadIdx.x & 15) == 0) atomicAdd(SS + ROW_SAMP + row, q); });
        pg8::Gemm g{MERGED, Wo_t, TX, DM, DM}; pg8::StaticOrder S; S.init(TX, DM, G, bx);
        pg8::EpiResid E{pg8::BigBufC{x_prompt, XTAIL}, pg8::BigBuf{out + O_Y, TAILF}, HB, SS};
        pg8::gemm_phase<pg8::EpiResid, pg8::StaticOrder, true, true>(lds, g, S, E);
    }
    GRID_BAR(5);

    if (IN(6)) {
        const KArgs ka = KA();
        for (int t = bx; t < 256; t += G)
            skinny_task(lds, HB + (size_t)ROW_SAMP * DM, DM, Wup_t, DM, 32 * t, 0, DM, [&](int row, int col, float v) {
                const float a = fmaxf(v * __builtin_amdgcn_rsqf(SS[ROW_SAMP + row] * (1.0f / DM) + RMS_EPS), 0.f);
                UB[(size_t)(ROW_SAMP + row) * DFF + col] = (bf16)(pk2(a * a, 0.f) & 0xffffu); });
        pg8::Gemm g{HB, Wup_t, TX, DFF, DM}; pg8::StaticOrder S; S.init(TX, DFF, G, bx);
        pg8::EpiUp E{SS, UB};
        pg8::gemm_phase<pg8::EpiUp, pg8::StaticOrder, true, true>(lds, g, S, E);
    }
    GRID_BAR(6);

    if (IN(7)) {
        const KArgs ka = KA();
        for (int t = bx; t < 256; t += G) { const int ksp = t >> 6;
            skinny_task(lds, UB + (size_t)ROW_SAMP * DFF, DFF, Wdn_t, DFF, 32 * (t & 63), 2048 * ksp, 2048, [&](int row, int col, float v) {
                PART[((size_t)ksp * 128 + row) * DM + col] = v; }); }
        pg8::Gemm g{UB, Wdn_t, TX, DM, DFF}; pg8::StaticOrder S; S.init(TX, DM, G, bx);
#if DUP_PHASE == 7
        if (lo == 0) { pg8::EpiProj E0{HB, DM, HB, DM}; pg8::gemm_phase<pg8::EpiProj, pg8::StaticOrder, true, true>(lds, g, S, E0); } else
#endif
        { pg8::EpiDown E{pg8::BigBuf{out + O_Y, TAILF}};
        pg8::gemm_phase<pg8::EpiDown, pg8::StaticOrder, true, true>(lds, g, S, E); }
    }
    GRID_BAR(7);

    if (IN(8)) {
        const KArgs ka = KA();
        const float* gf = ka->in[25];
        for (int m = gw; m < TX + NSAMP; m += NGW) {
            const bool smp = (m >= TX);
            const float* src = smp ? TAILF + (size_t)(m - TX) * DM : out + O_Y + (size_t)m * DM;
            float* dst = smp ? out + O_YS + (size_t)(m - TX) * DM : out + O_Y + (size_t)m * DM;
            f32x4 v[8]; float s = 0.f;
#pragma unroll
            for (int j = 0; j < 8; ++j) { v[j] = *((const f32x4*)src + lane + 64 * j);
                if (smp) {
#pragma unroll
                    for (int ks = 0; ks < 4; ++ks) v[j] += *((const f32x4*)(PART + ((size_t)ks * 128 + (m - TX)) * DM) + lane + 64 * j); }
                s += (v[j].x * v[j].x + v[j].y * v[j].y) + (v[j].z * v[j].z + v[j].w * v[j].w); }
            const float r = __builtin_amdgcn_rsqf(wave_sum(s) * (1.0f / DM) + RMS_EPS);
#pragma unroll
            for (int j = 0; j < 8; ++j) { const f32x4 gg = *((const f32x4*)gf + lane + 64 * j); *((f32x4*)dst + lane + 64 * j) = v[j] * r * gg; }
        }
    }
#undef IN
#undef GRID_BAR
#undef G
#undef bx
#undef gw
#undef NGW
#undef ws
#undef out
#undef x_prompt
#undef x_sample
}

extern "C" void kernel_launch(void* const* d_in, const int* in_sizes, int n_in, void* d_out, int out_size, void* d_ws, size_t ws_size, hipStream_t stream) {
    static int grid = 0;
    if (grid == 0) {
        if (n_in != 26 || (size_t)out_size != O_END || ws_size < WS_END) { fprintf(stderr, "kernel_launch: unexpected shapes (n_in %d, out %d, ws %zu)\n", n_in, out_size, ws_size); grid = -1; return; }
        int dev = 0, cus = 0, per_cu = 0;
        if (hipGetDevice(&dev) != hipSuccess || hipDeviceGetAttribute(&cus, hipDeviceAttributeMultiprocessorCount, dev) != hipSuccess) { grid = -1; return; }
        if (hipFuncSetAttribute((const void*)griffin_fwd, hipFuncAttributeMaxDynamicSharedMemorySize, LDS_BYTES) != hipSuccess) { fprintf(stderr, "kernel_launch: hipFuncSetAttribute failed\n"); grid = -1; return; }
        if (hipOccupancyMaxActiveBlocksPerMultiprocessor(&per_cu, (const void*)griffin_fwd, NWAVES * 64, LDS_BYTES) != hipSuccess || per_cu < 1) { fprintf(stderr, "kernel_launch: occupancy query says %d\n", per_cu); (void)hipGetLastError(); grid = -1; return; }
        grid = cus;
        if (grid % 8 != 0 || grid > 256) { fprintf(stderr, "kernel_launch: unexpected CU count %d\n", cus); if (grid > 256) grid = 256; }
    }
    if (grid < 0) return;
    Args a{};
    for (int i = 0; i < 26; ++i) a.in[i] = (const float*)d_in[i];
    a.out = (float*)d_out; a.ws = (unsigned char*)d_ws;
    if (MK_N_LAUNCHES == 1) {
        const int ncut = (DUP_PHASE >= 0) ? 2 : 1;
        const int kd = DUP_PHASE % 100;
        for (int li = 0; li < ncut; ++li) {
            if (ncut == 1) { a.ph_lo = 0; a.ph_hi = N_PHASES; }
            else if (li == 0) { a.ph_lo = 0; a.ph_hi = kd + 1; }
            else { a.ph_lo = (DUP_PHASE >= 100) ? kd + 1 : kd; a.ph_hi = N_PHASES; }
            if (hipMemsetAsync((char*)d_ws + WS_CTL, 0, CTL_ZERO_BYTES, stream) != hipSuccess) { fprintf(stderr, "kernel_launch: hipMemsetAsync failed\n"); return; }
            if (li == 1 && DUP_PHASE == 5) (void)hipMemsetAsync((char*)d_ws + WS_SS, 0, (size_t)MROWS * 4, stream);
            void* kargs[] = {&a};
            hipError_t e = hipLaunchCooperativeKernel((const void*)griffin_fwd, dim3(grid), dim3(NWAVES * 64), kargs, LDS_BYTES, stream);
            if (e != hipSuccess) fprintf(stderr, "kernel_launch: cooperative launch failed: %s (grid %d)\n", hipGetErrorString(e), grid);
        }
    } else {
        for (int p = 0; p < N_PHASES; ++p) { a.ph_lo = p; a.ph_hi = p + 1; hipLaunchKernelGGL(griffin_fwd, dim3(grid), dim3(NWAVES * 64), LDS_BYTES, stream, a); }
    }
}
```

Measured before the change: 2.157 ms.

## Fuse attention and LRU output GEMMs into one K=2048 mixed GEMM with gate ratio

The LRU output and attention output are written side by side into a single MIX buffer, and W_lru_out and W_attn_out are stacked so both branches come from one GEMM with K=2048. A mid-K hook rescales the accumulator by sigmoid(g_attn)/sigmoid(g_lru) halfway through, and the epilogue then multiplies by sigmoid(g_lru). This removes the fp32 intermediate round trip between the two GEMMs. The fp32 residual buffers are also dropped in favour of bf16 HB reloads, and the weight transpose and norm prologue are widened. The trade-off is that scaling the gates as a ratio can be numerically unstable when a gate is saturated, and the residual is now read back at bf16 precision.

```diff
diff --git a/kernel.hip b/kernel.hip
--- a/kernel.hip
+++ b/kernel.hip
@@ -56,7 +56,7 @@
 __device__ __forceinline__ float sigmoidf_(float x) { return __builtin_amdgcn_rcpf(1.0f + __builtin_amdgcn_exp2f(-1.4426950408889634f * x)); }
 
 struct EpiProj {
-    static constexpr bool PERM = true;
+    static constexpr bool PERM = true, HAS_MID = false;
     bf16_t* O0; int ldc0; bf16_t* O1; int ldc1;
     __device__ __forceinline__ void operator()(const f32x4 (&acc)[2][2][4][2], const Unit& u, int wr, int wc, int fr, int fq) const {
         bf16_t* O = u.kind ? O1 : O0; const int ldc = u.kind ? ldc1 : ldc0;
@@ -71,65 +71,71 @@
                     *(u32x4*)(rowp + bj * HALF) = w; } }
     }
 };
-struct BigBuf { float* main; float* tail;
-    __device__ __forceinline__ float* tile(int pm) const { return pm < 64 ? main + (size_t)pm * 256 * 2048 : tail; } };
-struct BigBufC { const float* main; const float* tail;
-    __device__ __forceinline__ const float* tile(int pm) const { return pm < 64 ? main + (size_t)pm * 256 * 2048 : tail; } };
-
-struct EpiGateF32 {
-    static constexpr bool PERM = true;
-    BigBuf T; const bf16_t* gate; int gld;
+struct EpiNull {
+    static constexpr bool PERM = true, HAS_MID = false;
     __device__ __forceinline__ void operator()(const f32x4 (&acc)[2][2][4][2], const Unit& u, int wr, int wc, int fr, int fq) const {
-        const int rl0 = wr * 64 + fr; const int col0 = u.pn * BM + wc * 32 + 8 * fq; float* tb = T.tile(u.pm);
 #pragma unroll
         for (int ai = 0; ai < 2; ++ai)
 #pragma unroll
-            for (int m = 0; m < 4; ++m) { const int rl = rl0 + ai * HALF + m * 16; const bf16_t* gp = gate + (size_t)(u.pm * BM + rl) * gld + col0; float* tp = tb + (size_t)rl * 2048 + col0;
-#pragma unroll
-                for (int bj = 0; bj < 2; ++bj) { const u32x4 g = *(const u32x4*)(gp + bj * HALF); const f32x4 v0 = acc[ai][bj][m][0], v1 = acc[ai][bj][m][1];
+            for (int bj = 0; bj < 2; ++bj)
+#pragma unroll
+                for (int m = 0; m < 4; ++m)
+#pragma unroll
+                    for (int n = 0; n < 2; ++n) asm volatile("" :: "v"(acc[ai][bj][m][n]));
+    }
+};
+struct EpiMergeFused {
+    static constexpr bool PERM = true, HAS_MID = true;
+    const bf16_t* ga; const bf16_t* gl; int gld; bf16_t* O;
+    __device__ __forceinline__ void mid(f32x4 (&acc)[2][2][4][2], const Unit& u, int wr, int wc, int fr, int fq) const {
+        int rl0 = wr * 64 + fr; int col0 = u.pn * BM + wc * 32 + 8 * fq;
+        asm volatile("" : "+v"(rl0), "+v"(col0));
+#pragma unroll
+        for (int ai = 0; ai < 2; ++ai)
+#pragma unroll
+            for (int m = 0; m < 4; ++m) { const size_t grow = (size_t)(u.pm * BM + rl0 + ai * HALF + m * 16);
+                const bf16_t* ap = ga + grow * gld + col0; const bf16_t* lp = gl + grow * gld + col0;
+#pragma unroll
+                for (int bj = 0; bj < 2; ++bj) { const u32x4 a = *(const u32x4*)(ap + bj * HALF), l = *(const u32x4*)(lp + bj * HALF);
+#define MF_RATIO(aw, lw, HI) ((1.0f + __builtin_amdgcn_exp2f(-1.4426950408889634f * (HI ? bf_hi(lw) : bf_lo(lw)))) * __builtin_amdgcn_rcpf(1.0f + __builtin_amdgcn_exp2f(-1.4426950408889634f * (HI ? bf_hi(aw) : bf_lo(aw)))))
+                    f32x4& v0 = acc[ai][bj][m][0]; f32x4& v1 = acc[ai][bj][m][1];
+                    v0[0] *= MF_RATIO(a.x, l.x, 0); v0[1] *= MF_RATIO(a.x, l.x, 1); v0[2] *= MF_RATIO(a.y, l.y, 0); v0[3] *= MF_RATIO(a.y, l.y, 1);
+                    v1[0] *= MF_RATIO(a.z, l.z, 0); v1[1] *= MF_RATIO(a.z, l.z, 1); v1[2] *= MF_RATIO(a.w, l.w, 0); v1[3] *= MF_RATIO(a.w, l.w, 1);
+#undef MF_RATIO
+                }
+                asm volatile("" ::: "memory"); }
+    }
+    __device__ __forceinline__ void operator()(const f32x4 (&acc)[2][2][4][2], const Unit& u, int wr, int wc, int fr, int fq) const {
+        const int rl0 = wr * 64 + fr; const int col0 = u.pn * BM + wc * 32 + 8 * fq;
+#pragma unroll
+        for (int ai = 0; ai < 2; ++ai)
+#pragma unroll
+            for (int m = 0; m < 4; ++m) { const size_t grow = (size_t)(u.pm * BM + rl0 + ai * HALF + m * 16);
+                const bf16_t* lp = gl + grow * gld + col0; bf16_t* op = O + grow * 2048 + col0;
+#pragma unroll
+                for (int bj = 0; bj < 2; ++bj) { const u32x4 g = *(const u32x4*)(lp + bj * HALF); const f32x4 v0 = acc[ai][bj][m][0], v1 = acc[ai][bj][m][1];
                     f32x4 o0, o1;
                     o0[0] = sigmoidf_(bf_lo(g.x)) * v0[0]; o0[1] = sigmoidf_(bf_hi(g.x)) * v0[1]; o0[2] = sigmoidf_(bf_lo(g.y)) * v0[2]; o0[3] = sigmoidf_(bf_hi(g.y)) * v0[3];
                     o1[0] = sigmoidf_(bf_lo(g.z)) * v1[0]; o1[1] = sigmoidf_(bf_hi(g.z)) * v1[1]; o1[2] = sigmoidf_(bf_lo(g.w)) * v1[2]; o1[3] = sigmoidf_(bf_hi(g.w)) * v1[3];
-                    *(f32x4*)(tp + bj * HALF) = o0; *(f32x4*)(tp + bj * HALF + 4) = o1; }
-                asm volatile("" ::: "memory"); }
-    }
-};
-struct EpiMerge {
-    static constexpr bool PERM = true;
-    BigBufC T; const bf16_t* gate; int gld; bf16_t* O;
-    __device__ __forceinline__ void operator()(const f32x4 (&acc)[2][2][4][2], const Unit& u, int wr, int wc, int fr, int fq) const {
-        const int rl0 = wr * 64 + fr; const int col0 = u.pn * BM + wc * 32 + 8 * fq; const float* tb = T.tile(u.pm);
-#pragma unroll
-        for (int ai = 0; ai < 2; ++ai)
-#pragma unroll
-            for (int m = 0; m < 4; ++m) { const int rl = rl0 + ai * HALF + m * 16; const size_t grow = (size_t)(u.pm * BM + rl);
-                const bf16_t* gp = gate + grow * gld + col0; const float* tp = tb + (size_t)rl * 2048 + col0; bf16_t* op = O + grow * 2048 + col0;
-#pragma unroll
-                for (int bj = 0; bj < 2; ++bj) { const u32x4 g = *(const u32x4*)(gp + bj * HALF); const f32x4 t0 = *(const f32x4*)(tp + bj * HALF), t1 = *(const f32x4*)(tp + bj * HALF + 4);
-                    const f32x4 v0 = acc[ai][bj][m][0], v1 = acc[ai][bj][m][1];
-                    f32x4 o0, o1;
-                    o0[0] = sigmoidf_(bf_lo(g.x)) * v0[0] + t0[0]; o0[1] = sigmoidf_(bf_hi(g.x)) * v0[1] + t0[1]; o0[2] = sigmoidf_(bf_lo(g.y)) * v0[2] + t0[2]; o0[3] = sigmoidf_(bf_hi(g.y)) * v0[3] + t0[3];
-                    o1[0] = sigmoidf_(bf_lo(g.z)) * v1[0] + t1[0]; o1[1] = sigmoidf_(bf_hi(g.z)) * v1[1] + t1[1]; o1[2] = sigmoidf_(bf_lo(g.w)) * v1[2] + t1[2]; o1[3] = sigmoidf_(bf_hi(g.w)) * v1[3] + t1[3];
                     u32x4 w; w.x = cvt_pk_bf16(o0[0], o0[1]); w.y = cvt_pk_bf16(o0[2], o0[3]); w.z = cvt_pk_bf16(o1[0], o1[1]); w.w = cvt_pk_bf16(o1[2], o1[3]);
                     *(u32x4*)(op + bj * HALF) = w; }
                 asm volatile("" ::: "memory"); }
     }
 };
 struct EpiResid {
-    static constexpr bool PERM = true;
-    BigBufC X; BigBuf Hh; bf16_t* HB; float* ss;
+    static constexpr bool PERM = true, HAS_MID = false;
+    const float* X; bf16_t* HB; float* ss;
     __device__ __forceinline__ void operator()(const f32x4 (&acc)[2][2][4][2], const Unit& u, int wr, int wc, int fr, int fq) const {
-        const int rl0 = wr * 64 + fr; const int col0 = u.pn * BM + wc * 32 + 8 * fq; const float* xb = X.tile(u.pm); float* hb_ = Hh.tile(u.pm);
+        const int rl0 = wr * 64 + fr; const int col0 = u.pn * BM + wc * 32 + 8 * fq;
 #pragma unroll
         for (int ai = 0; ai < 2; ++ai)
 #pragma unroll
-            for (int m = 0; m < 4; ++m) { const int rl = rl0 + ai * HALF + m * 16; const size_t grow = (size_t)(u.pm * BM + rl);
-                const float* xp = xb + (size_t)rl * 2048 + col0; float* hp = hb_ + (size_t)rl * 2048 + col0; bf16_t* op = HB + grow * 2048 + col0; float q = 0.f;
+            for (int m = 0; m < 4; ++m) { const size_t grow = (size_t)(u.pm * BM + rl0 + ai * HALF + m * 16);
+                const float* xp = X + grow * 2048 + col0; bf16_t* op = HB + grow * 2048 + col0; float q = 0.f;
 #pragma unroll
                 for (int bj = 0; bj < 2; ++bj) { const f32x4 x0 = *(const f32x4*)(xp + bj * HALF), x1 = *(const f32x4*)(xp + bj * HALF + 4);
                     const f32x4 o0 = acc[ai][bj][m][0] + x0, o1 = acc[ai][bj][m][1] + x1;
                     q += (o0[0] * o0[0] + o0[1] * o0[1]) + (o0[2] * o0[2] + o0[3] * o0[3]) + (o1[0] * o1[0] + o1[1] * o1[1]) + (o1[2] * o1[2] + o1[3] * o1[3]);
-                    *(f32x4*)(hp + bj * HALF) = o0; *(f32x4*)(hp + bj * HALF + 4) = o1;
                     u32x4 w; w.x = cvt_pk_bf16(o0[0], o0[1]); w.y = cvt_pk_bf16(o0[2], o0[3]); w.z = cvt_pk_bf16(o1[0], o1[1]); w.w = cvt_pk_bf16(o1[2], o1[3]);
                     *(u32x4*)(op + bj * HALF) = w; }
                 q += __shfl_xor(q, 16); q += __shfl_xor(q, 32);
@@ -138,7 +144,7 @@
     }
 };
 struct EpiUp {
-    static constexpr bool PERM = true;
+    static constexpr bool PERM = true, HAS_MID = false;
     const float* ss; bf16_t* O;
     __device__ __forceinline__ void operator()(const f32x4 (&acc)[2][2][4][2], const Unit& u, int wr, int wc, int fr, int fq) const {
         const int row0 = u.pm * BM + wr * 64 + fr; const int col0 = u.pn * BM + wc * 32 + 8 * fq;
@@ -160,17 +166,18 @@
     }
 };
 struct EpiDown {
-    static constexpr bool PERM = true;
-    BigBuf Hh;
+    static constexpr bool PERM = true, HAS_MID = false;
+    const bf16_t* HB; float* Y;
     __device__ __forceinline__ void operator()(const f32x4 (&acc)[2][2][4][2], const Unit& u, int wr, int wc, int fr, int fq) const {
-        const int rl0 = wr * 64 + fr; const int col0 = u.pn * BM + wc * 32 + 8 * fq; float* hb_ = Hh.tile(u.pm);
+        const int rl0 = wr * 64 + fr; const int col0 = u.pn * BM + wc * 32 + 8 * fq;
 #pragma unroll
         for (int ai = 0; ai < 2; ++ai)
 #pragma unroll
-            for (int m = 0; m < 4; ++m) { const int rl = rl0 + ai * HALF + m * 16; float* hp = hb_ + (size_t)rl * 2048 + col0;
-#pragma unroll
-                for (int bj = 0; bj < 2; ++bj) { const f32x4 x0 = *(const f32x4*)(hp + bj * HALF), x1 = *(const f32x4*)(hp + bj * HALF + 4);
-                    *(f32x4*)(hp + bj * HALF) = acc[ai][bj][m][0] + x0; *(f32x4*)(hp + bj * HALF + 4) = acc[ai][bj][m][1] + x1; }
+            for (int m = 0; m < 4; ++m) { const size_t grow = (size_t)(u.pm * BM + rl0 + ai * HALF + m * 16); const bf16_t* hp = HB + grow * 2048 + col0; float* yp = Y + grow * 2048 + col0;
+#pragma unroll
+                for (int bj = 0; bj < 2; ++bj) { const u32x4 h = *(const u32x4*)(hp + bj * HALF);
+                    const f32x4 x0 = (f32x4){bf_lo(h.x), bf_hi(h.x), bf_lo(h.y), bf_hi(h.y)}, x1 = (f32x4){bf_lo(h.z), bf_hi(h.z), bf_lo(h.w), bf_hi(h.w)};
+                    *(f32x4*)(yp + bj * HALF) = acc[ai][bj][m][0] + x0; *(f32x4*)(yp + bj * HALF + 4) = acc[ai][bj][m][1] + x1; }
                 asm volatile("" ::: "memory"); }
     }
 };
@@ -236,6 +243,7 @@
             const char* a2 = last ? nA : cA + (size_t)(t + 2) * kstep; const char* b2 = last ? nB : cB + (size_t)(t + 2) * kstep;
             const char* a3 = a2 + kstep; const char* b3 = b2 + kstep;
             if (last && has_next) S.a_ready(nxt);
+            if constexpr (Epi::HAS_MID) { if (t == nt / 2) E.mid(acc, cur, wr, wc, fr, fq); }
             if constexpr (SP2) {
             PG8_LDB(B0, 0, 0); PG8_LDB(B1, 0, 1); PG8_SCHED; PG8_LDA(At, 0, 0); PG8_STAGE(PG8_SA(1, 1), a1 + hstep, voffA);
             PG8_WAIT_V(8); PG8_WAIT_L(0); PG8_BAR; PG8_MMA(0, 0, At, B0); PG8_MMA(0, 1, At, B1); PG8_BAR; PG8_SCHED;
@@ -315,11 +323,9 @@
 constexpr size_t WS_PROJ = 82 * MiB;
 constexpr size_t WS_U = 82 * MiB;
 constexpr size_t WS_B = 342 * MiB;
-constexpr size_t WS_LRUO = WS_B, WS_ATTO = WS_B + (size_t)MROWS * 1024 * 2;
 constexpr size_t WS_C = 407 * MiB;
 constexpr size_t WS_WIN = WS_C, WS_VT = WS_C + 30 * MiB;
 constexpr size_t WS_TAILF = 472 * MiB, WS_XTAIL = 474 * MiB, WS_AGG = 476 * MiB, WS_SS = 479 * MiB, WS_END = 480 * MiB;
-constexpr int NCHUNK_SEQ = 257;
 constexpr int LDS_BYTES = 147456;
 
 struct Args { const float* in[26]; float* out; unsigned char* ws; int ph_lo, ph_hi; };
@@ -348,29 +354,44 @@
     return 1.0f - __builtin_amdgcn_exp2f(LOG2E * x);
 }
 
-DI void p0_transpose_item(const float* W, int K, int N, bf16* WT, int row_off, const float* kscale, LAS float* scr, int item, int lane) {
-    const int nblk = N / 32, kb = item / nblk, nb = item % nblk, k0 = 64 * kb, n0 = 32 * nb;
-#pragma unroll 8
-    for (int i = 0; i < 32; ++i) { const int kk = 2 * i + (lane >> 5); float v = W[(size_t)(k0 + kk) * N + n0 + (lane & 31)]; if (kscale) v *= kscale[k0 + kk]; scr[kk * 33 + (lane & 31)] = v; }
+constexpr int P0_SCR = 64 * 65 * 4;
+DI void p0_transpose64(const float* W, int N, bf16* WT, int ldT, int koff, const float* kscale, LAS float* scr, int kb, int nb, int lane) {
+    const int k0 = 64 * kb, n0 = 64 * nb;
+    const float* src = W + (size_t)k0 * N + n0 + lane;
+    float v[64];
+#pragma unroll
+    for (int i = 0; i < 64; ++i) v[i] = src[(size_t)i * N];
+    if (kscale) {
+#pragma unroll
+        for (int i = 0; i < 64; ++i) v[i] *= kscale[k0 + i]; }
+#pragma unroll
+    for (int i = 0; i < 64; ++i) scr[i * 65 + lane] = v[i];
     asm volatile("s_waitcnt lgkmcnt(0)" ::: "memory");
     const int c = lane & 7;
 #pragma unroll
-    for (int j = 0; j < 4; ++j) { const int n = (lane >> 3) + 8 * j; const LAS float* s = scr + (8 * c) * 33 + n;
-        u32x4 o; o.x = pk2(s[0 * 33], s[1 * 33]); o.y = pk2(s[2 * 33], s[3 * 33]); o.z = pk2(s[4 * 33], s[5 * 33]); o.w = pk2(s[6 * 33], s[7 * 33]);
-        *(u32x4*)(WT + (size_t)(row_off + n0 + n) * K + k0 + 8 * c) = o; }
+    for (int j = 0; j < 8; ++j) { const int n = (lane >> 3) + 8 * j; const LAS float* sp = scr + (8 * c) * 65 + n;
+        u32x4 o; o.x = pk2(sp[0 * 65], sp[1 * 65]); o.y = pk2(sp[2 * 65], sp[3 * 65]); o.z = pk2(sp[4 * 65], sp[5 * 65]); o.w = pk2(sp[6 * 65], sp[7 * 65]);
+        *(u32x4*)(WT + (size_t)(n0 + n) * ldT + koff + k0 + 8 * c) = o; }
     asm volatile("s_waitcnt lgkmcnt(0)" ::: "memory");
 }
-DI void p0_norm_row(const float* xrow, const float* g, bf16* orow, float* xcopy, int lane) {
-    f32x4 v[8]; float s = 0.f;
-#pragma unroll
-    for (int j = 0; j < 8; ++j) { v[j] = xrow ? *((const f32x4*)xrow + lane + 64 * j) : (f32x4){0.f, 0.f, 0.f, 0.f}; s += (v[j].x * v[j].x + v[j].y * v[j].y) + (v[j].z * v[j].z + v[j].w * v[j].w); }
-    if (xcopy) {
-#pragma unroll
-        for (int j = 0; j < 8; ++j) *((f32x4*)xcopy + lane + 64 * j) = v[j]; }
-    const float r = __builtin_amdgcn_rsqf(wave_sum(s) * (1.0f / DM) + RMS_EPS);
-#pragma unroll
-    for (int j = 0; j < 8; ++j) { const f32x4 gg = *((const f32x4*)g + lane + 64 * j); const f32x4 o = v[j] * r * gg;
-        u32x2 w; w.x = pk2(o.x, o.y); w.y = pk2(o.z, o.w); *((u32x2*)orow + lane + 64 * j) = w; }
+DI void p0_norm_rows2(const float* xr0, const float* xr1, const float* g, bf16* o0, bf16* o1, float* c0, float* c1, int lane) {
+    f32x4 v[2][8]; float s0 = 0.f, s1 = 0.f;
+#pragma unroll
+    for (int j = 0; j < 8; ++j) { v[0][j] = xr0 ? *((const f32x4*)xr0 + lane + 64 * j) : (f32x4){0.f, 0.f, 0.f, 0.f}; v[1][j] = xr1 ? *((const f32x4*)xr1 + lane + 64 * j) : (f32x4){0.f, 0.f, 0.f, 0.f}; }
+#pragma unroll
+    for (int j = 0; j < 8; ++j) { s0 += (v[0][j].x * v[0][j].x + v[0][j].y * v[0][j].y) + (v[0][j].z * v[0][j].z + v[0][j].w * v[0][j].w);
+                                  s1 += (v[1][j].x * v[1][j].x + v[1][j].y * v[1][j].y) + (v[1][j].z * v[1][j].z + v[1][j].w * v[1][j].w); }
+    if (c0) {
+#pragma unroll
+        for (int j = 0; j < 8; ++j) *((f32x4*)c0 + lane + 64 * j) = v[0][j]; }
+    if (c1) {
+#pragma unroll
+        for (int j = 0; j < 8; ++j) *((f32x4*)c1 + lane + 64 * j) = v[1][j]; }
+    const float r0 = __builtin_amdgcn_rsqf(wave_sum(s0) * (1.0f / DM) + RMS_EPS), r1 = __builtin_amdgcn_rsqf(wave_sum(s1) * (1.0f / DM) + RMS_EPS);
+#pragma unroll
+    for (int j = 0; j < 8; ++j) { const f32x4 gg = *((const f32x4*)g + lane + 64 * j); const f32x4 a = v[0][j] * r0 * gg, b2 = v[1][j] * r1 * gg;
+        u32x2 w; w.x = pk2(a.x, a.y); w.y = pk2(a.z, a.w); *((u32x2*)o0 + lane + 64 * j) = w;
+        w.x = pk2(b2.x, b2.y); w.y = pk2(b2.z, b2.w); *((u32x2*)o1 + lane + 64 * j) = w; }
 }
 
 DI int crow(int r, int hi) { return (r & 3) + 8 * (r >> 2) + 4 * hi; }
@@ -455,7 +476,7 @@
                 __builtin_amdgcn_sched_barrier(0);
             }
         }
-        bf16* op = atto + (size_t)tok * 1024 + h * 64;
+        bf16* op = atto + (size_t)tok * 2048 + h * 64;
 #pragma unroll
         for (int dt = 0; dt < 2; ++dt)
 #pragma unroll
@@ -542,12 +563,12 @@
     { const int hh = th >> 6, d = th & 63; float acc = 0.f;
 #pragma unroll
       for (int grp = 0; grp < 16; ++grp) acc += red[(grp * 16 + (d >> 2)) * 16 + hh * 4 + (d & 3)];
-      atto[row * 1024 + (4 * g + hh) * 64 + d] = (bf16)(pk2(acc, 0.f) & 0xffffu); }
+      atto[row * 2048 + (4 * g + hh) * 64 + d] = (bf16)(pk2(acc, 0.f) & 0xffffu); }
     __syncthreads();
 }
 
 constexpr int SK_KC = 512, SK_STRIDE = 1040, SK_BUF = 32 * SK_STRIDE;
-template <class F> DI void skinny_task(LAS unsigned char* lds, const bf16* A, int lda, const bf16* Wt, int ldw, int n0, int k0, int klen, F epi) {
+template <class F, class MF> DI void skinny_task(LAS unsigned char* lds, const bf16* A, int lda, const bf16* Wt, int ldw, int n0, int k0, int klen, int mid_chunk  , MF midf, F epi) {
     const int tid = threadIdx.x, lane = tid & 63, l15 = lane & 15, kq = lane >> 4; const int wave = __builtin_amdgcn_readfirstlane(tid >> 6);
     typedef float f32x4v __attribute__((ext_vector_type(4)));
     const int wcol = tid >> 4, wpart = tid & 15;
@@ -564,6 +585,9 @@
 #pragma unroll 1
     for (int c = 0; c < nch; ++c) {
         const bool more = (c + 1 < nch);
+        if (c == mid_chunk) {
+#pragma unroll
+            for (int r = 0; r < 4; ++r) { const int row = 16 * wave + 4 * kq + r; acc0[r] = midf(row, n0 + l15, acc0[r]); acc1[r] = midf(row, n0 + 16 + l15, acc1[r]); } }
         if (more) {
 #pragma unroll
             for (int i = 0; i < 4; ++i) wreg[i] = *(const u32x4*)(wsrc + (size_t)(c + 1) * SK_KC + i * 128); }
@@ -590,100 +614,135 @@
 constexpr int LRU_G = 0;
 constexpr int LRU_XCB = 65536;
 constexpr int LRU_COMP = 82944;
-constexpr int LRU_CARRY = 87040;
-constexpr int LRU_CARRY2 = 96256;
-constexpr int LRU_LDS = 100352;
+constexpr int LRU_HST = 87040;
+constexpr int LRU_LDS = 88064;
 struct LruP { const bf16* proj; const bf16* wg; const float* conv_w; const float* conv_b; const float* bgx; const float* bga; const float* aparam;
-              const float* state_conv; const float* state_h; float* agg; bf16* lruo; float* out_hs; };
+              const float* state_conv; const float* state_h; float* agg; bf16* lruo; float* out_hs; float* out_h; };
+DI int lru_ext_row(int seqc, int t) {
+    if (seqc == 0) return (t >= 0 && t < 16) ? ROW_META + t : -1;
+    const int tokn = 64 * (seqc - 1) + t; return (tokn >= 0) ? tokn : ROW_META + 16 + tokn;
+}
 template <int MODE>
-DI void lru_unit(LAS unsigned char* lds, const LruP& P, int seqc  , int n, const LAS float* carry) {
+DI void lru_run(LAS unsigned char* lds, const LruP& P, int n, int r) {
     const int tid = threadIdx.x, lane = tid & 63; const int wave = __builtin_amdgcn_readfirstlane(tid >> 6);
     typedef float f32x2v __attribute__((ext_vector_type(2)));
-    LAS float* G = (LAS float*)(lds + LRU_G); LAS float* XE = G; LAS f32x2v* COMP = (LAS f32x2v*)(lds + LRU_COMP);
-    const int nrows = (MODE != 2 && seqc == 0) ? 16 : 64;
-    const int row0 = (MODE == 2) ? ROW_SAMP + 64 * seqc : (seqc == 0 ? ROW_META : 64 * (seqc - 1));
+    LAS float* G = (LAS float*)(lds + LRU_G); LAS float* XE = G; LAS f32x2v* COMP = (LAS f32x2v*)(lds + LRU_COMP); LAS float* HST = (LAS float*)(lds + LRU_HST);
     const int ch = tid & 127, cg = n * 128 + ch; const int seg = __builtin_amdgcn_readfirstlane(tid >> 7);
     const int r32 = lane & 31, hi = lane >> 5;
     bf16x8 bw[8];
     { const bf16* wp = P.wg + ((size_t)(n * 256 + 32 * wave + r32)) * 128 + 8 * hi;
 #pragma unroll
       for (int ks = 0; ks < 8; ++ks) bw[ks] = *(const bf16x8*)(wp + 16 * ks); }
-    float yv[16];
-    if (MODE != 0) {
-#pragma unroll
-        for (int k = 0; k < 16; ++k) yv[k] = bf2f(P.proj[(size_t)(row0 + 16 * seg + k) * INW + C_YB + cg]); }
-    if (MODE != 2) {
-        for (int i = tid; i < 67 * 16; i += 512) { const int e = i >> 4, c8 = (i & 15) * 8; const int t = e - 3; u32x4 v = (u32x4){0u, 0u, 0u, 0u};
-            if (t < nrows) { int row = -1;
-                if (seqc == 0) { if (t >= 0) row = ROW_META + t; }
-                else { const int tokn = 64 * (seqc - 1) + t; row = (tokn >= 0) ? tokn : ROW_META + 16 + tokn; }
-                if (row >= 0) v = *(const u32x4*)(P.proj + (size_t)row * INW + C_XB + n * 128 + c8); }
-            *(LAS f32x4*)(XE + e * 128 + c8) = (f32x4){bflo(v.x), bfhi(v.x), bflo(v.y), bfhi(v.y)};
-            *(LAS f32x4*)(XE + e * 128 + c8 + 4) = (f32x4){bflo(v.z), bfhi(v.z), bflo(v.w), bfhi(v.w)}; }
+    const float w0 = P.conv_w[0 * LRUW + cg], w1 = P.conv_w[1 * LRUW + cg], w2 = P.conv_w[2 * LRUW + cg], w3 = P.conv_w[3 * LRUW + cg], cb = P.conv_b[cg];
+    const int gcol = 32 * wave + r32;
+    const float gbias = (wave < 4) ? P.bgx[n * 128 + gcol] : P.bga[n * 128 + gcol - 128];
+    const float ap = P.aparam[cg]; const float ex = __expf(-ap);
+    const float sp = (ex < 0.03f) ? ex * (1.0f - ex * (0.5f - ex * (0.333333333f - ex * (0.25f - ex * 0.2f)))) : logf(1.0f + ex);
+    const int nunits = (MODE == 2) ? 1 : (r == 0 ? 9 : 8);
+    const int seq0 = (MODE == 2) ? 0 : (r == 0 ? 0 : 8 * r + 1);
+    float Pc = 1.f, Hc = 0.f;
+    if (MODE == 1) {
+        if (tid < 128) { float h = 0.f; float a_[32], b_[32];
+#pragma unroll
+            for (int q = 0; q < 32; ++q) { a_[q] = 1.f; b_[q] = 0.f; if (q < r) { a_[q] = P.agg[((size_t)q * 2 + 0) * LRUW + cg]; b_[q] = P.agg[((size_t)q * 2 + 1) * LRUW + cg]; } }
+#pragma unroll
+            for (int q = 0; q < 32; ++q) h = a_[q] * h + b_[q];
+            HST[tid] = h; }
+    }
+    u32x4 xe_n[3];
+#define LRU_PREFETCH(seqc_) do { \
+        _Pragma("unroll") for (int q_ = 0; q_ < 3; ++q_) { const int i_ = tid + 512 * q_; xe_n[q_] = (u32x4){0u, 0u, 0u, 0u}; \
+            if (i_ < 67 * 16) { const int row_ = lru_ext_row((seqc_), (i_ >> 4) - 3); if (row_ >= 0) xe_n[q_] = *(const u32x4*)(P.proj + (size_t)row_ * INW + C_XB + n * 128 + (i_ & 15) * 8); } } \
+        } while (0)
+    if (MODE != 2) LRU_PREFETCH(seq0);
+#pragma unroll 1
+    for (int j = 0; j < nunits; ++j) {
+        int tid_o = tid; asm volatile("" : "+v"(tid_o));
+        const int ch = tid_o & 127, cg = n * 128 + ch, r32 = tid_o & 31, hi = (tid_o >> 5) & 1, gcol = 32 * wave + r32;
+        const int seqc = seq0 + j;
+        const int nrows = (MODE != 2 && seqc == 0) ? 16 : 64;
+        float yv[16];
+        if (MODE == 1) {
+            const bf16* yp = P.proj + (size_t)((seqc > 0 ? 64 * (seqc - 1) : 0) + 16 * seg) * INW + C_YB + cg;
+#pragma unroll
+            for (int k = 0; k < 16; ++k) yv[k] = bf2f(yp[(size_t)k * INW]); }
+        if (MODE == 2) {
+#pragma unroll
+            for (int k = 0; k < 16; ++k) yv[k] = bf2f(P.proj[(size_t)(ROW_SAMP + 64 * r + 16 * seg + k) * INW + C_YB + cg]); }
+        if (MODE != 2) {
+#pragma unroll
+            for (int q = 0; q < 3; ++q) { const int i = tid + 512 * q; if (i < 67 * 16) { const int e = i >> 4, c8 = (i & 15) * 8; const u32x4 v = xe_n[q];
+                *(LAS f32x4*)(XE + e * 128 + c8) = (f32x4){bflo(v.x), bfhi(v.x), bflo(v.y), bfhi(v.y)};
+                *(LAS f32x4*)(XE + e * 128 + c8 + 4) = (f32x4){bflo(v.z), bfhi(v.z), bflo(v.w), bfhi(v.w)}; } }
+            __syncthreads();
+            if (j + 1 < nunits) LRU_PREFETCH(seqc + 1);
+        }
+        float xc[16];
+        if (MODE != 2) {
+            float x0 = XE[(16 * seg + 0) * 128 + ch], x1 = XE[(16 * seg + 1) * 128 + ch], x2 = XE[(16 * seg + 2) * 128 + ch];
+#pragma unroll
+            for (int k = 0; k < 16; ++k) { const float x3 = XE[(16 * seg + k + 3) * 128 + ch]; xc[k] = w0 * x0 + w1 * x1 + w2 * x2 + w3 * x3 + cb; x0 = x1; x1 = x2; x2 = x3; }
+        } else {
+#pragma unroll
+            for (int k = 0; k < 16; ++k) { const int t = 16 * seg + k; const int b = 64 * r + t; const float* scp = P.state_conv + (size_t)b * 3 * LRUW + cg;
+                xc[k] = w0 * scp[0] + w1 * scp[LRUW] + w2 * scp[2 * LRUW] + w3 * bf2f(P.proj[(size_t)(ROW_SAMP + b) * INW + C_XB + cg]) + cb; }
+        }
+#pragma unroll
+        for (int k = 0; k < 16; ++k) { const int t = 16 * seg + k; if (t >= nrows) xc[k] = 0.f;
+            *(LAS bf16*)(lds + LRU_XCB + t * 272 + ch * 2) = (bf16)(pk2(xc[k], 0.f) & 0xffffu); }
         __syncthreads();
-    }
-    float xc[16];
-    { const float w0 = P.conv_w[0 * LRUW + cg], w1 = P.conv_w[1 * LRUW + cg], w2 = P.conv_w[2 * LRUW + cg], w3 = P.conv_w[3 * LRUW + cg], cb = P.conv_b[cg];
-      if (MODE != 2) {
-          float x0 = XE[(16 * seg + 0) * 128 + ch], x1 = XE[(16 * seg + 1) * 128 + ch], x2 = XE[(16 * seg + 2) * 128 + ch];
-#pragma unroll
-          for (int k = 0; k < 16; ++k) { const float x3 = XE[(16 * seg + k + 3) * 128 + ch]; xc[k] = w0 * x0 + w1 * x1 + w2 * x2 + w3 * x3 + cb; x0 = x1; x1 = x2; x2 = x3; }
-      } else {
-#pragma unroll
-          for (int k = 0; k < 16; ++k) { const int t = 16 * seg + k; const int b = 64 * seqc + t; const float* scp = P.state_conv + (size_t)b * 3 * LRUW + cg;
-              xc[k] = w0 * scp[0] + w1 * scp[LRUW] + w2 * scp[2 * LRUW] + w3 * bf2f(P.proj[(size_t)(row0 + t) * INW + C_XB + cg]) + cb; }
-      }
-#pragma unroll
-      for (int k = 0; k < 16; ++k) { const int t = 16 * seg + k; if (t >= nrows) xc[k] = 0.f;
-          *(LAS bf16*)(lds + LRU_XCB + t * 272 + ch * 2) = (bf16)(pk2(xc[k], 0.f) & 0xffffu); } }
-    __syncthreads();
-    { f32x16 acc0 = {}, acc1 = {};
-#pragma unroll
-      for (int ks = 0; ks < 8; ++ks) {
-          const bf16x8 a0 = *(const LAS bf16x8*)(lds + LRU_XCB + r32 * 272 + (16 * ks + 8 * hi) * 2);
-          const bf16x8 a1 = *(const LAS bf16x8*)(lds + LRU_XCB + (r32 + 32) * 272 + (16 * ks + 8 * hi) * 2);
-          acc0 = __builtin_amdgcn_mfma_f32_32x32x16_bf16(a0, bw[ks], acc0, 0, 0, 0);
-          acc1 = __builtin_amdgcn_mfma_f32_32x32x16_bf16(a1, bw[ks], acc1, 0, 0, 0);
-      }
-      const int col = 32 * wave + r32;
-      const float bias = (wave < 4) ? P.bgx[n * 128 + col] : P.bga[n * 128 + col - 128];
-#pragma unroll
-      for (int r = 0; r < 16; ++r) { const int t = crow(r, hi); G[t * 256 + col] = sigm(acc0[r] + bias); G[(t + 32) * 256 + col] = sigm(acc1[r] + bias); }
-    }
-    __syncthreads();
-    float av[16], bv[16];
-    { const float ap = P.aparam[cg]; const float ex = __expf(-ap);
-      const float sp = (ex < 0.03f) ? ex * (1.0f - ex * (0.5f - ex * (0.333333333f - ex * (0.25f - ex * 0.2f)))) : logf(1.0f + ex);
-#pragma unroll
-      for (int k = 0; k < 16; ++k) { const int t = 16 * seg + k;
-          const float gx = G[t * 256 + ch], ga = G[t * 256 + 128 + ch];
-          const float loga = -8.0f * ga * sp; av[k] = __builtin_amdgcn_exp2f(LOG2E * loga); bv[k] = sqrtf(neg_expm1(2.0f * loga)) * gx * xc[k];
-          if (MODE != 2 && t >= nrows) { av[k] = 1.f; bv[k] = 0.f; } } }
-    if (MODE == 2) {
-#pragma unroll
-        for (int k = 0; k < 16; ++k) { const int t = 16 * seg + k; const int b = 64 * seqc + t;
-            const float h = av[k] * P.state_h[(size_t)b * LRUW + cg] + bv[k]; P.out_hs[(size_t)b * LRUW + cg] = h;
-            P.lruo[(size_t)(row0 + t) * 1024 + cg] = (bf16)(pk2(gelu_tanh(yv[k]) * h, 0.f) & 0xffffu); }
+        { f32x16 acc0 = {}, acc1 = {};
+#pragma unroll
+          for (int ks = 0; ks < 8; ++ks) {
+              const bf16x8 a0 = *(const LAS bf16x8*)(lds + LRU_XCB + r32 * 272 + (16 * ks + 8 * hi) * 2);
+              const bf16x8 a1 = *(const LAS bf16x8*)(lds + LRU_XCB + (r32 + 32) * 272 + (16 * ks + 8 * hi) * 2);
+              acc0 = __builtin_amdgcn_mfma_f32_32x32x16_bf16(a0, bw[ks], acc0, 0, 0, 0);
+              acc1 = __builtin_amdgcn_mfma_f32_32x32x16_bf16(a1, bw[ks], acc1, 0, 0, 0);
+          }
+#pragma unroll
+          for (int q = 0; q < 16; ++q) { const int t = crow(q, hi); G[t * 256 + gcol] = sigm(acc0[q] + gbias); G[(t + 32) * 256 + gcol] = sigm(acc1[q] + gbias); }
+        }
         __syncthreads();
-        return;
-    }
-    { float p = 1.f, h = 0.f;
-#pragma unroll
-      for (int k = 0; k < 16; ++k) { h = av[k] * h + bv[k]; p *= av[k]; }
-      COMP[seg * 128 + ch] = (f32x2v){p, h}; }
-    __syncthreads();
-    if (MODE == 0) {
-        if (seg == 3) { float p = 1.f, h = 0.f;
-#pragma unroll
-            for (int sI = 0; sI < 4; ++sI) { const f32x2v c = COMP[sI * 128 + ch]; h = c.x * h + c.y; p *= c.x; }
-            P.agg[((size_t)seqc * 2 + 0) * LRUW + cg] = p; P.agg[((size_t)seqc * 2 + 1) * LRUW + cg] = h; }
-    } else {
-        float h = carry[ch];
-        for (int sI = 0; sI < seg; ++sI) { const f32x2v c = COMP[sI * 128 + ch]; h = c.x * h + c.y; }
-#pragma unroll
-        for (int k = 0; k < 16; ++k) { h = av[k] * h + bv[k];
-            P.lruo[(size_t)(row0 + 16 * seg + k) * 1024 + cg] = (bf16)(pk2(gelu_tanh(yv[k]) * h, 0.f) & 0xffffu); }
-    }
+        float av[16], bv[16];
+#pragma unroll
+        for (int k = 0; k < 16; ++k) { const int t = 16 * seg + k;
+            const float gx = G[t * 256 + ch], ga = G[t * 256 + 128 + ch];
+            const float loga = -8.0f * ga * sp; av[k] = __builtin_amdgcn_exp2f(LOG2E * loga); bv[k] = sqrtf(neg_expm1(2.0f * loga)) * gx * xc[k];
+            if (MODE != 2 && t >= nrows) { av[k] = 1.f; bv[k] = 0.f; } }
+        if (MODE == 2) {
+#pragma unroll
+            for (int k = 0; k < 16; ++k) { const int t = 16 * seg + k; const int b = 64 * r + t;
+                const float h = av[k] * P.state_h[(size_t)b * LRUW + cg] + bv[k]; P.out_hs[(size_t)b * LRUW + cg] = h;
+                P.lruo[(size_t)(ROW_SAMP + b) * 2048 + cg] = (bf16)(pk2(gelu_tanh(yv[k]) * h, 0.f) & 0xffffu); }
+        } else {
+            { float p = 1.f, h = 0.f;
+#pragma unroll
+              for (int k = 0; k < 16; ++k) { h = av[k] * h + bv[k]; p *= av[k]; }
+              COMP[seg * 128 + ch] = (f32x2v){p, h}; }
+            __syncthreads();
+            if (MODE == 0) {
+                if (seg == 3) {
+#pragma unroll
+                    for (int sI = 0; sI < 4; ++sI) { const f32x2v c = COMP[sI * 128 + ch]; Hc = c.x * Hc + c.y; Pc *= c.x; } }
+            } else {
+                float h = HST[(j & 1) * 128 + ch];
+                for (int sI = 0; sI < seg; ++sI) { const f32x2v c = COMP[sI * 128 + ch]; h = c.x * h + c.y; }
+                if (seqc > 0) {
+                    bf16* op = P.lruo + (size_t)(64 * (seqc - 1) + 16 * seg) * 2048 + cg;
+#pragma unroll
+                    for (int k = 0; k < 16; ++k) { h = av[k] * h + bv[k]; op[(size_t)k * 2048] = (bf16)(pk2(gelu_tanh(yv[k]) * h, 0.f) & 0xffffu); }
+                } else {
+#pragma unroll
+                    for (int k = 0; k < 16; ++k) h = av[k] * h + bv[k];
+                }
+                if (seg == 3) HST[((j + 1) & 1) * 128 + ch] = h;
+            }
+        }
+    }
+#undef LRU_PREFETCH
+    if (MODE == 0 && seg == 3) { P.agg[((size_t)r * 2 + 0) * LRUW + cg] = Pc; P.agg[((size_t)r * 2 + 1) * LRUW + cg] = Hc; }
+    if (MODE == 1 && seg == 3 && r == 31) P.out_h[cg] = HST[(nunits & 1) * 128 + ch];
+    __syncthreads();
 }
 
 #define RLX_AGENT __ATOMIC_RELAXED, __HIP_MEMORY_SCOPE_AGENT
@@ -747,7 +806,7 @@
     }
     __syncthreads();
 }
-constexpr int MISC_OFF = 131072 + 320;
+constexpr int MISC_OFF = 147456 - 128;
 constexpr size_t WS_CTL = 0, CTL_ZERO_BYTES = 65536;
 constexpr int CW_BAR = 4096;
 
@@ -768,15 +827,13 @@
 #define Wo_t ((bf16*)(ws + WS_WO))
 #define Wup_t ((bf16*)(ws + WS_WUP))
 #define Wdn_t ((bf16*)(ws + WS_WDN))
-#define Wlru_t ((bf16*)(ws + WS_WLRU))
-#define Watt_t ((bf16*)(ws + WS_WATT))
+#define Wmix_t ((bf16*)(ws + WS_WLRU))
 #define Wg_t ((bf16*)(ws + WS_WG))
 #define Win_t ((bf16*)(ws + WS_WIN))
 #define XN ((bf16*)(ws + WS_B))
 #define PROJ ((bf16*)(ws + WS_PROJ))
 #define VT ((bf16*)(ws + WS_VT))
-#define LRUO ((bf16*)(ws + WS_LRUO))
-#define ATTO ((bf16*)(ws + WS_ATTO))
+#define MIX ((bf16*)(ws + WS_B))
 #define MERGED ((bf16*)(ws + WS_C))
 #define HB ((bf16*)(ws + WS_B))
 #define UB ((bf16*)(ws + WS_U))
@@ -804,6 +861,8 @@
 #if MK_N_LAUNCHES == 1
 #if defined(ALL_CG_SYNC)
 #define GRID_BAR(k) do { if (IN(k) && IN((k) + 1)) { cg::this_grid().sync(); } } while (0)
+#elif defined(PLAIN_LAUNCH)
+#define GRID_BAR(k) do { if (IN(k) && IN((k) + 1)) { xcd_barrier(xbar); } } while (0)
 #else
 #define GRID_BAR(k) do { if (IN(k) && IN((k) + 1)) { if ((k) == 0) cg::this_grid().sync(); else xcd_barrier(xbar); } } while (0)
 #endif
@@ -813,23 +872,27 @@
 
     if (IN(0)) {
         const KArgs ka = KA();
-        LAS float* scr = (LAS float*)(lds + wave * 16384);
-        constexpr int I_IN = 32 * 240, I_O = 32 * 64, I_UP = 32 * 256, I_DN = 128 * 64, I_L = 16 * 64, I_G = 128;
+        LAS float* scr = (LAS float*)(lds + wave * P0_SCR);
+        constexpr int I_IN = 32 * 120, I_O = 32 * 32, I_UP = 32 * 128, I_DN = 128 * 32, I_L = 16 * 32, I_G = 64;
         constexpr int NITEMS = I_IN + I_O + I_UP + I_DN + 2 * I_L + I_G;
         for (int it = gw; it < NITEMS; it += NGW) {
             int r = it;
-            if (r < I_IN) { p0_transpose_item(ka->in[10], DM, INW, Win_t, 0, nullptr, scr, r, lane); continue; } r -= I_IN;
-            if (r < I_O) { p0_transpose_item(ka->in[21], DM, DM, Wo_t, 0, nullptr, scr, r, lane); continue; } r -= I_O;
-            if (r < I_UP) { p0_transpose_item(ka->in[23], DM, DFF, Wup_t, 0, ka->in[22], scr, r, lane); continue; } r -= I_UP;
-            if (r < I_DN) { p0_transpose_item(ka->in[24], DFF, DM, Wdn_t, 0, nullptr, scr, r, lane); continue; } r -= I_DN;
-            if (r < I_L) { p0_transpose_item(ka->in[19], LRUW, DM, Wlru_t, 0, nullptr, scr, r, lane); continue; } r -= I_L;
-            if (r < I_L) { p0_transpose_item(ka->in[20], LRUW, DM, Watt_t, 0, nullptr, scr, r, lane); continue; } r -= I_L;
-            { const int nb = r >> 4, which = (r >> 3) & 1, sub = r & 7;
-              p0_transpose_item((which ? ka->in[15] : ka->in[13]) + (size_t)nb * 128 * 128, 128, 128, Wg_t + (size_t)nb * 256 * 128, which * 128, nullptr, scr, sub, lane); }
-        }
-        for (int m = gw; m < MROWS; m += NGW) {
-            const float* xr = (m < TX) ? x_prompt + (size_t)m * DM : (m < ROW_META) ? x_sample + (size_t)(m - ROW_SAMP) * DM : (m < ROW_PAD) ? ka->in[8] + (size_t)(m - ROW_META) * DM : nullptr;
-            p0_norm_row(xr, ka->in[9], XN + (size_t)m * DM, (m >= TX) ? XTAIL + (size_t)(m - TX) * DM : nullptr, lane);
+            if (r < I_IN) { p0_transpose64(ka->in[10], INW, Win_t, DM, 0, nullptr, scr, r / 120, r % 120, lane); continue; } r -= I_IN;
+            if (r < I_O) { p0_transpose64(ka->in[21], DM, Wo_t, DM, 0, nullptr, scr, r >> 5, r & 31, lane); continue; } r -= I_O;
+            if (r < I_UP) { p0_transpose64(ka->in[23], DFF, Wup_t, DM, 0, ka->in[22], scr, r >> 7, r & 127, lane); continue; } r -= I_UP;
+            if (r < I_DN) { p0_transpose64(ka->in[24], DM, Wdn_t, DFF, 0, nullptr, scr, r >> 5, r & 31, lane); continue; } r -= I_DN;
+            if (r < I_L) { p0_transpose64(ka->in[20], DM, Wmix_t, DM, 0, nullptr, scr, r >> 5, r & 31, lane); continue; } r -= I_L;
+            if (r < I_L) { p0_transpose64(ka->in[19], DM, Wmix_t, DM, 1024, nullptr, scr, r >> 5, r & 31, lane); continue; } r -= I_L;
+            { const int nb = r >> 3, which = (r >> 2) & 1, sub = r & 3;
+              p0_transpose64((which ? ka->in[15] : ka->in[13]) + (size_t)nb * 128 * 128, 128, Wg_t + (size_t)nb * 256 * 128 + (size_t)which * 128 * 128, 128, 0, nullptr, scr, sub >> 1, sub & 1, lane); }
+        }
+        for (int m2 = gw; m2 < MROWS / 2; m2 += NGW) {
+            const float* xr[2];
+#pragma unroll
+            for (int q = 0; q < 2; ++q) { const int m = 2 * m2 + q;
+                xr[q] = (m < TX) ? x_prompt + (size_t)m * DM : (m < ROW_META) ? x_sample + (size_t)(m - ROW_SAMP) * DM : (m < ROW_PAD) ? ka->in[8] + (size_t)(m - ROW_META) * DM : nullptr; }
+            const int m = 2 * m2;
+            p0_norm_rows2(xr[0], xr[1], ka->in[9], XN + (size_t)m * DM, XN + (size_t)(m + 1) * DM, (m >= TX) ? XTAIL + (size_t)(m - TX) * DM : nullptr, (m >= TX) ? XTAIL + (size_t)(m + 1 - TX) * DM : nullptr, lane);
         }
         for (int i = bx * 512 + tid; i < MROWS; i += G * 512) SS[i] = 0.f;
     }
@@ -846,11 +909,11 @@
 
     if (IN(2)) {
         const KArgs ka = KA();
-        if (P2_PARTS & 1) for (int u = bx; u < 512; u += G) attn_unit(lds, PROJ, VT, ATTO, ka->in[18], u >> 2, u & 3);
-        LruP LP{PROJ, Wg_t, ka->in[11], ka->in[12], ka->in[14], ka->in[16], ka->in[17], ka->in[6], ka->in[7], AGG, LRUO, out + O_HS};
-        if (P2_PARTS & 2) for (int u = bx; u < NCHUNK_SEQ * 8; u += G) lru_unit<0>(lds, LP, u >> 3, u & 7, nullptr);
-        if (P2_PARTS & 4) { const int u = bx - (G - 16); if (u >= 0) lru_unit<2>(lds, LP, u >> 3, u & 7, nullptr); }
-        if (P2_PARTS & 8) for (int u = bx; u < 256; u += G) sample_attn_item(lds, PROJ, ka->in[2], ka->in[3], ka->in[4], ka->in[5], ka->in[18], ATTO, out + O_WKS, out + O_WVS, u >> 1, u & 1);
+        if (P2_PARTS & 1) for (int u = bx; u < 512; u += G) attn_unit(lds, PROJ, VT, MIX, ka->in[18], u >> 2, u & 3);
+        LruP LP{PROJ, Wg_t, ka->in[11], ka->in[12], ka->in[14], ka->in[16], ka->in[17], ka->in[6], ka->in[7], AGG, MIX + 1024, out + O_HS, out + O_H};
+        if (P2_PARTS & 2) lru_run<0>(lds, LP, bx & 7, bx >> 3);
+        if (P2_PARTS & 4) { const int u = bx - (G - 16); if (u >= 0) lru_run<2>(lds, LP, u & 7, u >> 3); }
+        if (P2_PARTS & 8) for (int u = bx; u < 256; u += G) sample_attn_item(lds, PROJ, ka->in[2], ka->in[3], ka->in[4], ka->in[5], ka->in[18], MIX, out + O_WKS, out + O_WVS, u >> 1, u & 1);
         const int gt = bx * 512 + tid, NT = G * 512;
         for (int i = gt; i < 16 * 256; i += NT) { const int r = i >> 8, c = i & 255; out[O_MK + i] = bf2f(PROJ[(size_t)(ROW_META + r) * INW + C_K + c]); out[O_MV + i] = bf2f(PROJ[(size_t)(ROW_META + r) * INW + C_V + c]); }
         for (int i = gt; i < 128 * 256; i += NT) { const int r = i >> 8, c = i & 255; out[O_WK + i] = bf2f(PROJ[(size_t)(TX - 128 + r) * INW + C_K + c]); out[O_WV + i] = bf2f(PROJ[(size_t)(TX - 128 + r) * INW + C_V + c]); }
@@ -858,68 +921,41 @@
         for (int i = gt; i < 128 * 3 * 1024; i += NT) { const int b = i / 3072, r = (i / 1024) % 3, c = i & 1023;
             out[O_CONVS + i] = (r < 2) ? ka->in[6][((size_t)b * 3 + r + 1) * LRUW + c] : bf2f(PROJ[(size_t)(ROW_SAMP + b) * INW + C_XB + c]); }
         for (int i = gt; i < 128 * 128; i += NT) { const int row = ROW_META + (i >> 7), c8 = (i & 127) * 8;
-            *(u32x4*)(ATTO + (size_t)row * 1024 + c8) = (u32x4){0u, 0u, 0u, 0u}; *(u32x4*)(LRUO + (size_t)row * 1024 + c8) = (u32x4){0u, 0u, 0u, 0u}; }
+            *(u32x4*)(MIX + (size_t)row * 2048 + c8) = (u32x4){0u, 0u, 0u, 0u}; *(u32x4*)(MIX + (size_t)row * 2048 + 1024 + c8) = (u32x4){0u, 0u, 0u, 0u}; }
     }
     GRID_BAR(2);
 
     if (IN(3)) {
         const KArgs ka = KA();
-        LruP LP{PROJ, Wg_t, ka->in[11], ka->in[12], ka->in[14], ka->in[16], ka->in[17], ka->in[6], ka->in[7], AGG, LRUO, out + O_HS};
-        const int n = bx & 7, cb = bx >> 3, cstep = G >> 3;
-        LAS float* carry = (LAS float*)(lds + LRU_CARRY2);
-        {
-            typedef float f32x2v __attribute__((ext_vector_type(2)));
-            LAS f32x2v* RC = (LAS f32x2v*)(lds + LRU_CARRY);
-            for (int task = tid; task < 9 * 128; task += 512) { const int rj = task >> 7, chn = task & 127;
-                const int k0 = (rj == 0) ? 0 : cb + 1 + cstep * (rj - 1), k1 = (rj == 8) ? NCHUNK_SEQ : cb + 1 + cstep * rj;
-                float p = 1.f, h = 0.f; const float* ap = AGG + (size_t)k0 * 2 * LRUW + n * 128 + chn;
-                int k = k0;
-                for (; k + 8 <= k1; k += 8) { float a8[8], b8[8];
-#pragma unroll
-                    for (int q = 0; q < 8; ++q) { a8[q] = ap[(size_t)(2 * q) * LRUW]; b8[q] = ap[(size_t)(2 * q + 1) * LRUW]; }
-#pragma unroll
-                    for (int q = 0; q < 8; ++q) { h = a8[q] * h + b8[q]; p *= a8[q]; }
-                    ap += 16 * LRUW; }
-                for (; k < k1; ++k) { const float a1 = ap[0], b1 = ap[LRUW]; h = a1 * h + b1; p *= a1; ap += 2 * LRUW; }
-                RC[rj * 128 + chn] = (f32x2v){p, h}; }
-            __syncthreads();
-            if (tid < 128) { float h = 0.f;
-#pragma unroll
-                for (int rj = 0; rj < 9; ++rj) { const f32x2v c = RC[rj * 128 + tid]; h = c.x * h + c.y; if (rj < 8) carry[rj * 128 + tid] = h; }
-                if (cb == 0) out[O_H + n * 128 + tid] = h; }
-        }
-        { int slot = 0; for (int c = cb; c < 256; c += cstep, ++slot) lru_unit<1>(lds, LP, c + 1, n, carry + slot * 128); }
-        for (int t = bx; t < 64; t += G)
-            skinny_task(lds, ATTO + (size_t)ROW_SAMP * 1024, 1024, Watt_t, 1024, 32 * t, 0, 1024, [&](int row, int col, float v) {
-                TAILF[(size_t)row * DM + col] = sigm(bf2f(PROJ[(size_t)(ROW_SAMP + row) * INW + C_GA + col])) * v; });
-        pg8::Gemm g{ATTO, Watt_t, TX, DM, 1024}; pg8::StaticOrder S; S.init(TX, DM, G, bx);
-        pg8::EpiGateF32 E{pg8::BigBuf{out + O_Y, TAILF}, PROJ + C_GA, INW};
-        pg8::gemm_phase<pg8::EpiGateF32, pg8::StaticOrder, true, true>(lds, g, S, E);
+        LruP LP{PROJ, Wg_t, ka->in[11], ka->in[12], ka->in[14], ka->in[16], ka->in[17], ka->in[6], ka->in[7], AGG, MIX + 1024, out + O_HS, out + O_H};
+        lru_run<1>(lds, LP, bx & 7, bx >> 3);
     }
     GRID_BAR(3);
 
     if (IN(4)) {
         const KArgs ka = KA();
         for (int t = bx; t < 64; t += G)
-            skinny_task(lds, LRUO + (size_t)ROW_SAMP * 1024, 1024, Wlru_t, 1024, 32 * t, 0, 1024, [&](int row, int col, float v) {
-                const float o = sigm(bf2f(PROJ[(size_t)(ROW_SAMP + row) * INW + C_GL + col])) * v + TAILF[(size_t)row * DM + col];
-                MERGED[(size_t)(ROW_SAMP + row) * DM + col] = (bf16)(pk2(o, 0.f) & 0xffffu); });
-        pg8::Gemm g{LRUO, Wlru_t, TX, DM, 1024}; pg8::StaticOrder S; S.init(TX, DM, G, bx);
-        pg8::EpiMerge E{pg8::BigBufC{out + O_Y, TAILF}, PROJ + C_GL, INW, MERGED};
-        pg8::gemm_phase<pg8::EpiMerge, pg8::StaticOrder, true, true>(lds, g, S, E);
+            skinny_task(lds, MIX + (size_t)ROW_SAMP * DM, DM, Wmix_t, DM, 32 * t, 0, DM, 2,
+                [&](int row, int col, float v) { const bf16* gp = PROJ + (size_t)(ROW_SAMP + row) * INW + col;
+                    return v * (1.0f + __builtin_amdgcn_exp2f(-LOG2E * bf2f(gp[C_GL]))) * __builtin_amdgcn_rcpf(1.0f + __builtin_amdgcn_exp2f(-LOG2E * bf2f(gp[C_GA]))); },
+                [&](int row, int col, float v) { const float o = sigm(bf2f(PROJ[(size_t)(ROW_SAMP + row) * INW + C_GL + col])) * v;
+                    MERGED[(size_t)(ROW_SAMP + row) * DM + col] = (bf16)(pk2(o, 0.f) & 0xffffu); });
+        pg8::Gemm g{MIX, Wmix_t, TX, DM, DM}; pg8::StaticOrder S; S.init(TX, DM, G, bx);
+        pg8::EpiMergeFused E{PROJ + C_GA, PROJ + C_GL, INW, MERGED};
+        pg8::gemm_phase<pg8::EpiMergeFused, pg8::StaticOrder, true, true>(lds, g, S, E);
     }
     GRID_BAR(4);
 
     if (IN(5)) {
         const KArgs ka = KA();
         for (int t = bx; t < 64; t += G)
-            skinny_task(lds, MERGED + (size_t)ROW_SAMP * DM, DM, Wo_t, DM, 32 * t, 0, DM, [&](int row, int col, float v) {
+            skinny_task(lds, MERGED + (size_t)ROW_SAMP * DM, DM, Wo_t, DM, 32 * t, 0, DM, -1, [](int, int, float v) { return v; }, [&](int row, int col, float v) {
                 const float h = XTAIL[(size_t)row * DM + col] + v;
                 TAILF[(size_t)row * DM + col] = h; HB[(size_t)(ROW_SAMP + row) * DM + col] = (bf16)(pk2(h, 0.f) & 0xffffu);
                 float q = h * h; q += __shfl_xor(q, 1); q += __shfl_xor(q, 2); q += __shfl_xor(q, 4); q += __shfl_xor(q, 8);
                 if ((threadIdx.x & 15) == 0) atomicAdd(SS + ROW_SAMP + row, q); });
         pg8::Gemm g{MERGED, Wo_t, TX, DM, DM}; pg8::StaticOrder S; S.init(TX, DM, G, bx);
-        pg8::EpiResid E{pg8::BigBufC{x_prompt, XTAIL}, pg8::BigBuf{out + O_Y, TAILF}, HB, SS};
+        pg8::EpiResid E{x_prompt, HB, SS};
         pg8::gemm_phase<pg8::EpiResid, pg8::StaticOrder, true, true>(lds, g, S, E);
     }
     GRID_BAR(5);
@@ -927,25 +963,28 @@
     if (IN(6)) {
         const KArgs ka = KA();
         for (int t = bx; t < 256; t += G)
-            skinny_task(lds, HB + (size_t)ROW_SAMP * DM, DM, Wup_t, DM, 32 * t, 0, DM, [&](int row, int col, float v) {
+            skinny_task(lds, HB + (size_t)ROW_SAMP * DM, DM, Wup_t, DM, 32 * t, 0, DM, -1, [](int, int, float v) { return v; }, [&](int row, int col, float v) {
                 const float a = fmaxf(v * __builtin_amdgcn_rsqf(SS[ROW_SAMP + row] * (1.0f / DM) + RMS_EPS), 0.f);
                 UB[(size_t)(ROW_SAMP + row) * DFF + col] = (bf16)(pk2(a * a, 0.f) & 0xffffu); });
         pg8::Gemm g{HB, Wup_t, TX, DFF, DM}; pg8::StaticOrder S; S.init(TX, DFF, G, bx);
-        pg8::EpiUp E{SS, UB};
-        pg8::gemm_phase<pg8::EpiUp, pg8::StaticOrder, true, true>(lds, g, S, E);
+#if DUP_PHASE == 6 && defined(PROBE_NOSTORE)
+        if (lo == 0) { pg8::EpiNull E0{}; pg8::gemm_phase<pg8::EpiNull, pg8::StaticOrder, true, true>(lds, g, S, E0); } else
+#endif
+        { pg8::EpiUp E{SS, UB};
+        pg8::gemm_phase<pg8::EpiUp, pg8::StaticOrder, true, true>(lds, g, S, E); }
     }
     GRID_BAR(6);
 
     if (IN(7)) {
         const KArgs ka = KA();
         for (int t = bx; t < 256; t += G) { const int ksp = t >> 6;
-            skinny_task(lds, UB + (size_t)ROW_SAMP * DFF, DFF, Wdn_t, DFF, 32 * (t & 63), 2048 * ksp, 2048, [&](int row, int col, float v) {
+            skinny_task(lds, UB + (size_t)ROW_SAMP * DFF, DFF, Wdn_t, DFF, 32 * (t & 63), 2048 * ksp, 2048, -1, [](int, int, float v) { return v; }, [&](int row, int col, float v) {
                 PART[((size_t)ksp * 128 + row) * DM + col] = v; }); }
         pg8::Gemm g{UB, Wdn_t, TX, DM, DFF}; pg8::StaticOrder S; S.init(TX, DM, G, bx);
 #if DUP_PHASE == 7
         if (lo == 0) { pg8::EpiProj E0{HB, DM, HB, DM}; pg8::gemm_phase<pg8::EpiProj, pg8::StaticOrder, true, true>(lds, g, S, E0); } else
 #endif
-        { pg8::EpiDown E{pg8::BigBuf{out + O_Y, TAILF}};
+        { pg8::EpiDown E{HB, out + O_Y};
         pg8::gemm_phase<pg8::EpiDown, pg8::StaticOrder, true, true>(lds, g, S, E); }
     }
     GRID_BAR(7);
@@ -1006,8 +1045,12 @@
             if (hipMemsetAsync((char*)d_ws + WS_CTL, 0, CTL_ZERO_BYTES, stream) != hipSuccess) { fprintf(stderr, "kernel_launch: hipMemsetAsync failed\n"); return; }
             if (li == 1 && DUP_PHASE == 5) (void)hipMemsetAsync((char*)d_ws + WS_SS, 0, (size_t)MROWS * 4, stream);
             void* kargs[] = {&a};
+#if defined(PLAIN_LAUNCH)
+            (void)kargs; hipLaunchKernelGGL(griffin_fwd, dim3(grid), dim3(NWAVES * 64), LDS_BYTES, stream, a);
+#else
             hipError_t e = hipLaunchCooperativeKernel((const void*)griffin_fwd, dim3(grid), dim3(NWAVES * 64), kargs, LDS_BYTES, stream);
             if (e != hipSuccess) fprintf(stderr, "kernel_launch: cooperative launch failed: %s (grid %d)\n", hipGetErrorString(e), grid);
+#endif
         }
     } else {
         for (int p = 0; p < N_PHASES; ++p) { a.ph_lo = p; a.ph_hi = p + 1; hipLaunchKernelGGL(griffin_fwd, dim3(grid), dim3(NWAVES * 64), LDS_BYTES, stream, a); }
```

Result: faster. 2.015 ms (-6.6%).
